# Optimization experiments

Measured on AMD Instinct MI355X. Metric: run time of the kernel, lower is better.

## Reference

```python
"""Hybrid diffusion / flow-matching backbone: DEPTH post-norm (DeepNorm) layers over
latent tokens with an un-noised context prefix that shares the same layer weights.

Each layer: adaLN-modulated input -> one combined input projection whose columns are
split among three parallel head groups
  A  2-D neighbourhood attention (min(8,ROWS) x 16 grid window + all context keys,
     learned per-head 2-D relative position bias),
  B  bidirectional gated linear attention (GLA, chunked, per-direction low-rank
     forget gates; each latent scan starts from the final context state),
  C  grouped-query attention with QK-RMSNorm and 2-D axial rotary positions
     (all latent keys + all context keys in one softmax, 128-query blocks),
concatenated over head groups -> one output projection -> gated DeepNorm residual +
LayerNorm, then an adaLN-modulated SwiGLU FFN sub-layer with the same residual form.
Context tokens are modulated by c_ctx and read only context tokens.

Inputs:  x (BATCH, SEQ, D_MODEL), c (BATCH, D_MODEL), ctx (BATCH, CTX_LEN, D_MODEL),
         c_ctx (D_MODEL,), per-layer parameters stacked over a leading DEPTH axis.
Output:  latent stream (BATCH, SEQ, D_MODEL).
"""
import jax
import jax.numpy as jnp
from jax import lax
import numpy as np

D_MODEL = 1024
BATCH = 16
SEQ = 2048
DEPTH = 2

CTX_LEN = 256
GRID_W = 64
HEAD_DIM = 64

NA_HEADS = 6
NA_WIN_ROWS = 8
NA_WIN_COLS = 16

GLA_HEADS = 4
GLA_DK = 32
GLA_DV = 64
GLA_RANK = 16
GLA_GATE_NORM = 16.0
GLA_CHUNK = 64

GQA_Q_HEADS = 6
GQA_KV_HEADS = 2
GQA_REP = GQA_Q_HEADS // GQA_KV_HEADS
Q_BLOCK = 128
ROPE_THETA = 10000.0
ROPE_AXIS_PAIRS = HEAD_DIM // 4

FFN_HIDDEN = ((8 * D_MODEL + 3 * 256 - 1) // (3 * 256)) * 256

NA_W = NA_HEADS * HEAD_DIM
GLA_KW = GLA_HEADS * GLA_DK
GLA_VW = GLA_HEADS * GLA_DV
GQA_QW = GQA_Q_HEADS * HEAD_DIM
GQA_KVW = GQA_KV_HEADS * HEAD_DIM
MIX_W = NA_W + GLA_VW + GQA_QW
IN_WIDTHS = (NA_W, NA_W, NA_W, GLA_KW, GLA_KW, GLA_VW, GLA_VW, 2 * GLA_RANK, GQA_QW, GQA_KVW, GQA_KVW)
IN_COLS = sum(IN_WIDTHS)
IN_SPLITS = [int(s) for s in np.cumsum(IN_WIDTHS)[:-1]]

DEEPNORM_ALPHA = (2.0 * DEPTH) ** 0.25
DEEPNORM_BETA = (8.0 * DEPTH) ** -0.25
LN_EPS = 1e-5
RMS_EPS = 1e-6


def layer_norm(x, g, b):
    xf = x.astype(jnp.float32)
    mu = jnp.mean(xf, axis=-1, keepdims=True)
    var = jnp.mean(jnp.square(xf - mu), axis=-1, keepdims=True)
    return ((xf - mu) * lax.rsqrt(var + LN_EPS) * g + b).astype(x.dtype)


def rms_norm(x, w):
    xf = x.astype(jnp.float32)
    ms = jnp.mean(jnp.square(xf), axis=-1, keepdims=True)
    return (xf * lax.rsqrt(ms + RMS_EPS) * w).astype(x.dtype)


def modulate(x, shift, scale):
    return x * (1 + scale) + shift


def to_heads(t, n_heads):
    b, n, _ = t.shape
    return t.reshape(b, n, n_heads, -1).transpose(0, 2, 1, 3)


def merge_heads(t):
    b, h, n, d = t.shape
    return t.transpose(0, 2, 1, 3).reshape(b, n, h * d)


def flip_seq(t):
    return jnp.flip(t, axis=2)


def axial_rope_tables(n_tokens):
    t = jnp.arange(n_tokens)
    row = (t // GRID_W).astype(jnp.float32)
    col = (t % GRID_W).astype(jnp.float32)
    inv_freq = ROPE_THETA ** (-jnp.arange(ROPE_AXIS_PAIRS, dtype=jnp.float32) / ROPE_AXIS_PAIRS)
    ang_r = row[:, None] * inv_freq
    ang_c = col[:, None] * inv_freq
    ang = jnp.concatenate([ang_r, ang_r, ang_c, ang_c], axis=-1)
    return jnp.cos(ang), jnp.sin(ang)


def apply_axial_rope(x, cos, sin):
    xf = x.astype(jnp.float32)
    x1, x2, x3, x4 = jnp.split(xf, 4, axis=-1)
    rot = jnp.concatenate([-x2, x1, -x4, x3], axis=-1)
    return (xf * cos + rot * sin).astype(x.dtype)


def context_attention(q, k, v):
    s = jnp.einsum('bgrqd,bgkd->bgrqk', q, k, preferred_element_type=jnp.float32) * (q.shape[-1] ** -0.5)
    p = jax.nn.softmax(s, axis=-1).astype(v.dtype)
    return jnp.einsum('bgrqk,bgkd->bgrqd', p, v)


def neighborhood_attention(q, k, v, k_ctx, v_ctx, rpb):
    B, H, N, d = q.shape
    rows = N // GRID_W
    wr = min(NA_WIN_ROWS, rows)
    scale = d ** -0.5
    qg = q.reshape(B, H, rows, GRID_W, d)
    kg = k.reshape(B, H, rows, GRID_W, d)
    vg = v.reshape(B, H, rows, GRID_W, d)
    cols = jnp.arange(GRID_W)
    col_start = jnp.clip(cols - NA_WIN_COLS // 2, 0, GRID_W - NA_WIN_COLS)
    col_in = (cols[None, :] >= col_start[:, None]) & (cols[None, :] < col_start[:, None] + NA_WIN_COLS)
    dc_idx = jnp.clip(cols[None, :] - cols[:, None], -(NA_WIN_COLS - 1), NA_WIN_COLS - 1) + (NA_WIN_COLS - 1)

    def row_block(r):
        rs = jnp.clip(r - wr // 2, 0, rows - wr)
        q_r = lax.dynamic_index_in_dim(qg, r, axis=2, keepdims=False)
        k_s = lax.dynamic_slice_in_dim(kg, rs, wr, axis=2)
        v_s = lax.dynamic_slice_in_dim(vg, rs, wr, axis=2)
        dr_idx = rs + jnp.arange(wr) - r + (NA_WIN_ROWS - 1)
        bias = rpb[:, dr_idx[None, :, None], dc_idx[:, None, :]]
        s_lat = jnp.einsum('bhqd,bhrkd->bhqrk', q_r, k_s, preferred_element_type=jnp.float32) * scale + bias.astype(jnp.float32)
        s_lat = jnp.where(col_in[:, None, :], s_lat, -jnp.inf).reshape(B, H, GRID_W, wr * GRID_W)
        s_ctx = jnp.einsum('bhqd,bhcd->bhqc', q_r, k_ctx, preferred_element_type=jnp.float32) * scale
        p = jax.nn.softmax(jnp.concatenate([s_lat, s_ctx], axis=-1), axis=-1).astype(v.dtype)
        p_lat = p[..., : wr * GRID_W].reshape(B, H, GRID_W, wr, GRID_W)
        p_ctx = p[..., wr * GRID_W:]
        return jnp.einsum('bhqrk,bhrkd->bhqd', p_lat, v_s) + jnp.einsum('bhqc,bhcd->bhqd', p_ctx, v_ctx)

    o = lax.map(row_block, jnp.arange(rows))
    return o.transpose(1, 2, 0, 3, 4).reshape(B, H, N, d)


def gqa_latent_attention(q, k, v, k_ctx, v_ctx):
    B, G, R, N, d = q.shape
    nb = N // Q_BLOCK
    keys = jnp.concatenate([k, k_ctx], axis=2)
    vals = jnp.concatenate([v, v_ctx], axis=2)
    qb = q.reshape(B, G, R, nb, Q_BLOCK, d).transpose(3, 0, 1, 2, 4, 5)

    def block(q_blk):
        s = jnp.einsum('bgrqd,bgkd->bgrqk', q_blk, keys, preferred_element_type=jnp.float32) * (d ** -0.5)
        p = jax.nn.softmax(s, axis=-1).astype(vals.dtype)
        return jnp.einsum('bgrqk,bgkd->bgrqd', p, vals)

    o = lax.map(block, qb)
    return o.transpose(1, 2, 3, 0, 4, 5).reshape(B, G * R, N, d)


def gla_log_gates(lr, wa2, ba):
    B, N, _ = lr.shape
    z = jnp.einsum('bner,erk->ebnk', lr.reshape(B, N, 2, GLA_RANK), wa2) + ba[:, None, None, :]
    la = jax.nn.log_sigmoid(z.astype(jnp.float32)) / GLA_GATE_NORM
    la = la.reshape(2, B, N, GLA_HEADS, GLA_DK).transpose(0, 1, 3, 2, 4)
    return la[0], la[1]


def gla_chunked(q, k, v, log_a, s0):
    B, H, N, dk = q.shape
    dv = v.shape[-1]
    nc = N // GLA_CHUNK

    def to_chunks(t):
        return t.astype(jnp.float32).reshape(B, H, nc, GLA_CHUNK, t.shape[-1]).transpose(2, 0, 1, 3, 4)

    causal = jnp.tril(jnp.ones((GLA_CHUNK, GLA_CHUNK), dtype=bool))

    def step(S, xs):
        qi, ki, vi, gi = xs
        b = jnp.cumsum(gi, axis=-2)
        b_last = b[..., -1:, :]
        diff = b[..., :, None, :] - b[..., None, :, :]
        decay = jnp.exp(jnp.where(causal[:, :, None], diff, -jnp.inf))
        A = jnp.einsum('bhtd,bhsd,bhtsd->bhts', qi, ki, decay)
        o = jnp.einsum('bhts,bhsv->bhtv', A, vi) + jnp.einsum('bhtd,bhdv->bhtv', qi * jnp.exp(b), S)
        S = jnp.exp(b_last)[..., 0, :, None] * S + jnp.einsum('bhsd,bhsv->bhdv', ki * jnp.exp(b_last - b), vi)
        return S, o

    S, o = lax.scan(step, s0.astype(jnp.float32), (to_chunks(q), to_chunks(k), to_chunks(v), to_chunks(log_a)))
    return o.transpose(1, 2, 0, 3, 4).reshape(B, H, N, dv).astype(v.dtype), S


def gla_final_state(k, v, log_a):
    b = jnp.cumsum(log_a.astype(jnp.float32), axis=2)
    w = jnp.exp(b[:, :, -1:, :] - b)
    return jnp.einsum('bhsd,bhsv->bhdv', k.astype(jnp.float32) * w, v.astype(jnp.float32))


def gla_bidirectional(q, k, v, la_f, la_b, s_f, s_b):
    o_f, s_f_end = gla_chunked(q, k, v, la_f, s_f)
    o_b, s_b_end = gla_chunked(flip_seq(q), flip_seq(k), flip_seq(v), flip_seq(la_b), s_b)
    return o_f + flip_seq(o_b), s_f_end, s_b_end


def gla_output(o, norm_w, g):
    return merge_heads(rms_norm(o, norm_w)) * jax.nn.silu(g)


def token_mixers(u, uc, w_in, rpb, gla_wa2, gla_ba, gla_norm_w, q_norm_w, k_norm_w, rope_cos, rope_sin, ctx_out):
    B, N, _ = u.shape
    (na_q, na_k, na_v, gl_q, gl_k, gl_v, gl_g, gl_lr, ga_q, ga_k, ga_v) = jnp.split(u @ w_in, IN_SPLITS, axis=-1)
    (na_qc, na_kc, na_vc, gl_qc, gl_kc, gl_vc, gl_gc, gl_lrc, ga_qc, ga_kc, ga_vc) = jnp.split(uc @ w_in, IN_SPLITS, axis=-1)

    k_na_c = to_heads(na_kc, NA_HEADS)
    v_na_c = to_heads(na_vc, NA_HEADS)
    o_na = neighborhood_attention(to_heads(na_q, NA_HEADS), to_heads(na_k, NA_HEADS), to_heads(na_v, NA_HEADS), k_na_c, v_na_c, rpb)

    la_f, la_b = gla_log_gates(gl_lr, gla_wa2, gla_ba)
    la_fc, la_bc = gla_log_gates(gl_lrc, gla_wa2, gla_ba)
    k_gl_c = to_heads(gl_kc, GLA_HEADS)
    v_gl_c = to_heads(gl_vc, GLA_HEADS)
    if ctx_out:
        s0 = jnp.zeros((B, GLA_HEADS, GLA_DK, GLA_DV), jnp.float32)
        q_gl_c = to_heads(gl_qc, GLA_HEADS) * GLA_DK ** -0.5
        oc_gl, s_f, s_b = gla_bidirectional(q_gl_c, k_gl_c, v_gl_c, la_fc, la_bc, s0, s0)
    else:
        s_f = gla_final_state(k_gl_c, v_gl_c, la_fc)
        s_b = gla_final_state(flip_seq(k_gl_c), flip_seq(v_gl_c), flip_seq(la_bc))
    o_gl, _, _ = gla_bidirectional(to_heads(gl_q, GLA_HEADS) * GLA_DK ** -0.5, to_heads(gl_k, GLA_HEADS), to_heads(gl_v, GLA_HEADS), la_f, la_b, s_f, s_b)

    q_ga = apply_axial_rope(rms_norm(to_heads(ga_q, GQA_Q_HEADS), q_norm_w), rope_cos, rope_sin)
    k_ga = apply_axial_rope(rms_norm(to_heads(ga_k, GQA_KV_HEADS), k_norm_w), rope_cos, rope_sin)
    k_ga_c = rms_norm(to_heads(ga_kc, GQA_KV_HEADS), k_norm_w)
    v_ga_c = to_heads(ga_vc, GQA_KV_HEADS)
    o_ga = gqa_latent_attention(q_ga.reshape(B, GQA_KV_HEADS, GQA_REP, N, HEAD_DIM), k_ga, to_heads(ga_v, GQA_KV_HEADS), k_ga_c, v_ga_c)

    o = jnp.concatenate([merge_heads(o_na), gla_output(o_gl, gla_norm_w, gl_g), merge_heads(o_ga)], axis=-1)
    if not ctx_out:
        return o, None

    L = uc.shape[1]
    oc_na = context_attention(to_heads(na_qc, NA_HEADS)[:, :, None], k_na_c, v_na_c)[:, :, 0]
    q_ga_c = rms_norm(to_heads(ga_qc, GQA_Q_HEADS), q_norm_w).reshape(B, GQA_KV_HEADS, GQA_REP, L, HEAD_DIM)
    oc_ga = context_attention(q_ga_c, k_ga_c, v_ga_c).reshape(B, GQA_Q_HEADS, L, HEAD_DIM)
    oc = jnp.concatenate([merge_heads(oc_na), gla_output(oc_gl, gla_norm_w, gl_gc), merge_heads(oc_ga)], axis=-1)
    return o, oc


def swiglu(u, w_ffn_in, w_ffn_out):
    a, b = jnp.split(u @ w_ffn_in, 2, axis=-1)
    return (jax.nn.silu(a) * b) @ w_ffn_out


def setup_inputs(seed: int = 0) -> dict:
    key = jax.random.key(seed)
    ks = jax.random.split(key, 20)

    def nrm(k, shape, scale):
        return jax.random.normal(k, shape, jnp.float32) * scale

    L = DEPTH
    return {
        'x': nrm(ks[0], (BATCH, SEQ, D_MODEL), 1.0),
        'c': nrm(ks[1], (BATCH, D_MODEL), 1.0),
        'ctx': nrm(ks[2], (BATCH, CTX_LEN, D_MODEL), 1.0),
        'c_ctx': nrm(ks[3], (D_MODEL,), 1.0),
        'w_ada': nrm(ks[4], (L, D_MODEL, 6 * D_MODEL), 0.5 * D_MODEL ** -0.5),
        'b_ada': nrm(ks[5], (L, 6 * D_MODEL), 0.02),
        'w_in': nrm(ks[6], (L, D_MODEL, IN_COLS), D_MODEL ** -0.5),
        'na_rpb': nrm(ks[7], (L, NA_HEADS, 2 * NA_WIN_ROWS - 1, 2 * NA_WIN_COLS - 1), 0.1),
        'gla_wa2': nrm(ks[8], (L, 2, GLA_RANK, GLA_KW), GLA_RANK ** -0.5),
        'gla_ba': nrm(ks[9], (L, 2, GLA_KW), 0.02),
        'gla_norm_w': 1.0 + nrm(ks[10], (L, GLA_DV), 0.05),
        'gqa_qnorm_w': 1.0 + nrm(ks[11], (L, HEAD_DIM), 0.05),
        'gqa_knorm_w': 1.0 + nrm(ks[12], (L, HEAD_DIM), 0.05),
        'w_out': nrm(ks[13], (L, MIX_W, D_MODEL), DEEPNORM_BETA * MIX_W ** -0.5),
        'ln1_g': 1.0 + nrm(ks[14], (L, D_MODEL), 0.05),
        'ln1_b': nrm(ks[15], (L, D_MODEL), 0.02),
        'w_ffn_in': nrm(ks[16], (L, D_MODEL, 2 * FFN_HIDDEN), D_MODEL ** -0.5),
        'w_ffn_out': nrm(ks[17], (L, FFN_HIDDEN, D_MODEL), DEEPNORM_BETA * FFN_HIDDEN ** -0.5),
        'ln2_g': 1.0 + nrm(ks[18], (L, D_MODEL), 0.05),
        'ln2_b': nrm(ks[19], (L, D_MODEL), 0.02),
    }


def reference(x, c, ctx, c_ctx, w_ada, b_ada, w_in, na_rpb, gla_wa2, gla_ba, gla_norm_w, gqa_qnorm_w, gqa_knorm_w, w_out, ln1_g, ln1_b, w_ffn_in, w_ffn_out, ln2_g, ln2_b):
    rope_cos, rope_sin = axial_rope_tables(x.shape[1])
    silu_c = jax.nn.silu(c)
    silu_cc = jax.nn.silu(c_ctx)
    xc = ctx
    for l in range(DEPTH):
        ctx_out = l < DEPTH - 1
        mod = (silu_c @ w_ada[l] + b_ada[l])[:, None, :]
        mod_c = silu_cc @ w_ada[l] + b_ada[l]
        sh1, sc1, g1, sh2, sc2, g2 = jnp.split(mod, 6, axis=-1)
        sh1c, sc1c, g1c, sh2c, sc2c, g2c = jnp.split(mod_c, 6, axis=-1)

        o, oc = token_mixers(modulate(x, sh1, sc1), modulate(xc, sh1c, sc1c), w_in[l], na_rpb[l], gla_wa2[l], gla_ba[l], gla_norm_w[l], gqa_qnorm_w[l], gqa_knorm_w[l], rope_cos, rope_sin, ctx_out)
        x = layer_norm(DEEPNORM_ALPHA * x + g1 * (o @ w_out[l]), ln1_g[l], ln1_b[l])
        x = layer_norm(DEEPNORM_ALPHA * x + g2 * swiglu(modulate(x, sh2, sc2), w_ffn_in[l], w_ffn_out[l]), ln2_g[l], ln2_b[l])
        if ctx_out:
            xc = layer_norm(DEEPNORM_ALPHA * xc + g1c * (oc @ w_out[l]), ln1_g[l], ln1_b[l])
            xc = layer_norm(DEEPNORM_ALPHA * xc + g2c * swiglu(modulate(xc, sh2c, sc2c), w_ffn_in[l], w_ffn_out[l]), ln2_g[l], ln2_b[l])
    return x
```

## Files before the change

kernel.hip:

```cpp
#include <hip/hip_runtime.h>
#include <hip/hip_cooperative_groups.h>
#include <cstdio>
#include <cstdint>
namespace cg = cooperative_groups;

#ifndef PM
#define PM 0x1ff
#endif
#ifndef DUP
#define DUP 0
#endif
#ifndef ONE_LAUNCH
#define ONE_LAUNCH 1
#endif

typedef unsigned short bf16_t;
typedef short bf16x8 __attribute__((ext_vector_type(8)));
typedef short s16x4 __attribute__((ext_vector_type(4)));
typedef float f32x4 __attribute__((ext_vector_type(4)));
typedef float f32x2 __attribute__((ext_vector_type(2)));
typedef unsigned u32x4 __attribute__((ext_vector_type(4)));
typedef unsigned u32x2 __attribute__((ext_vector_type(2)));
#define DI __device__ __forceinline__

constexpr int NB = 16, NSEQ = 2048, LC = 256, DM = 1024;
constexpr int NLAT = NB * NSEQ;
constexpr int NCTX = NB * LC;
constexpr int NROWS = NLAT + NCTX;
constexpr int PC = 2592;
constexpr int NPAD_IN = 2688;
constexpr int FH = 2816;
constexpr int C_NAQ = 0, C_NAK = 384, C_NAV = 768, C_GLQ = 1152, C_GLK = 1280, C_GLV = 1408, C_GLG = 1664,
              C_GAQ = 1920, C_GAK = 2304, C_GAV = 2432, C_GLR = 2560;
constexpr float ALPHA = 1.41421356237f;
constexpr float LOG2E = 1.44269504089f;
constexpr float QSCALE = 0.125f * LOG2E;

constexpr size_t al256(size_t x) { return (x + 255) & ~(size_t)255; }
constexpr size_t OFF_WTIN = 0;
constexpr size_t OFF_WTOUT = OFF_WTIN + al256((size_t)2 * NPAD_IN * 1024 * 2);
constexpr size_t OFF_WTFI = OFF_WTOUT + al256((size_t)2 * 1024 * 1024 * 2);
constexpr size_t OFF_WTFO = OFF_WTFI + al256((size_t)2 * 5632 * 1024 * 2);
constexpr size_t OFF_MOD = OFF_WTFO + al256((size_t)2 * 1024 * FH * 2);
constexpr size_t OFF_TAB = OFF_MOD + al256((size_t)2 * 17 * 6144 * 4);
constexpr size_t OFF_ROPE = OFF_TAB + al256((size_t)2 * 4 * 17 * 1024 * 4);
constexpr size_t OFF_ST1 = OFF_ROPE + al256((size_t)2 * 64 * 16 * 4);
constexpr size_t OFF_ST2 = OFF_ST1 + al256((size_t)NROWS * 16 * 4);
constexpr size_t OFF_LS = OFF_ST2 + al256((size_t)NROWS * 16 * 4);
constexpr size_t OFF_BL = OFF_LS + al256((size_t)NB * 4 * 2 * 36 * 2048 * 4);
constexpr size_t OFF_CTXY2 = OFF_BL + al256((size_t)NB * 4 * 2 * 36 * 32 * 4);
constexpr size_t OFF_UF = OFF_LS;
constexpr size_t OFF_Y1 = OFF_UF + al256((size_t)NROWS * 1024 * 2);
constexpr size_t OFF_P = OFF_Y1 + al256((size_t)NROWS * 1024 * 4);
constexpr size_t OFF_BAR = OFF_P + al256((size_t)NROWS * FH * 2);
constexpr size_t BAR_BYTES = 16384;
constexpr size_t WS_END = OFF_BAR + BAR_BYTES;

constexpr int SMEM_BYTES = 73728 + 6144;
constexpr int NPHASE = 20;

struct Params {
  const float *x, *c, *ctx, *c_ctx, *w_ada, *b_ada, *w_in, *na_rpb, *gla_wa2, *gla_ba, *gla_norm_w, *qnorm_w, *knorm_w,
      *w_out, *ln1_g, *ln1_b, *w_ffn_in, *w_ffn_out, *ln2_g, *ln2_b;
  float* out;
  char* ws;
  int ph_lo, ph_hi;
};

DI unsigned pack2(float lo, float hi) {
  unsigned r;
  asm("v_cvt_pk_bf16_f32 %0, %1, %2" : "=v"(r) : "v"(lo), "v"(hi));
  return r;
}
DI bf16_t f2bf(float f) { return (bf16_t)(pack2(f, 0.f) & 0xffffu); }
DI float bf2f(unsigned h) { return __uint_as_float(h << 16); }
DI float bflo(unsigned u) { return __uint_as_float(u << 16); }
DI float bfhi(unsigned u) { return __uint_as_float(u & 0xffff0000u); }
DI f32x4 mfma16(bf16x8 a, bf16x8 b, f32x4 c) { return __builtin_amdgcn_mfma_f32_16x16x32_bf16(a, b, c, 0, 0, 0); }
DI float siluf(float x) { return x / (1.f + __expf(-x)); }
DI int tidx() { int t = threadIdx.x; asm volatile("" : "+v"(t)); return t; }
DI float shx(float v, int m) { return __shfl_xor(v, m, 64); }

DI int dest_row(int kind, int n) {
  if (kind == 0) return n < 1920 ? n : (n < 1952 ? n + 640 : n - 32);
  if (kind == 2) { int q = n / FH, hd = n - q * FH; return (hd >> 6) * 128 + ((hd >> 5) & 1) * 64 + q * 32 + (hd & 31); }
  return n;
}

DI void wt_tile(const float* __restrict__ src, int K, int N, int kt, int nt, bf16_t* __restrict__ dst, int dstStride, int kind, char* smem) {
  float* tile = (float*)smem;
  const int tid = tidx(), k0 = kt * 64, n0 = nt * 64;
#pragma unroll 4
  for (int ii = 0; ii < 16; ++ii) {
    int i = (tid >> 6) + 4 * ii, j = tid & 63, n = n0 + j;
    tile[i * 65 + j] = (n < N) ? src[(size_t)(k0 + i) * N + n] : 0.f;
  }
  __syncthreads();
#pragma unroll 4
  for (int ii = 0; ii < 16; ++ii) {
    int jj = (tid >> 6) + 4 * ii, kk = tid & 63, n = n0 + jj;
    if (n < N) dst[((size_t)((k0 + kk) >> 5) * dstStride + dest_row(kind, n)) * 32 + ((k0 + kk) & 31)] = f2bf(tile[kk * 65 + jj]);
  }
}

DI void mod_item(const Params& p, int l, int cgi, char* smem) {
  float* sc = (float*)smem;
  float* red = sc + 17 * 256;
  const int tid = tidx(), col = tid & 31, kg = tid >> 5, n = cgi * 32 + col;
  float acc[17];
#pragma unroll
  for (int r = 0; r < 17; ++r) acc[r] = 0.f;
  const float* w = p.w_ada + (size_t)l * 1024 * 6144 + n;
  for (int kc = 0; kc < 4; ++kc) {
    __syncthreads();
#pragma unroll
    for (int r = 0; r < 17; ++r) {
      float v = (r < 16) ? p.c[r * 1024 + kc * 256 + tid] : p.c_ctx[kc * 256 + tid];
      sc[r * 256 + tid] = siluf(v);
    }
    __syncthreads();
#pragma unroll 4
    for (int kk = 0; kk < 32; ++kk) {
      int kl = kg * 32 + kk;
      float wv = w[(size_t)(kc * 256 + kl) * 6144];
#pragma unroll
      for (int r = 0; r < 17; ++r) acc[r] += sc[r * 256 + kl] * wv;
    }
  }
#pragma unroll
  for (int r = 0; r < 17; ++r) red[(kg * 17 + r) * 32 + col] = acc[r];
  __syncthreads();
  float* MOD = (float*)(p.ws + OFF_MOD);
  for (int o = tid; o < 17 * 32; o += 256) {
    int r = o >> 5, cc = o & 31;
    float s = p.b_ada[l * 6144 + cgi * 32 + cc];
#pragma unroll
    for (int g = 0; g < 8; ++g) s += red[(g * 17 + r) * 32 + cc];
    MOD[((size_t)l * 17 + r) * 6144 + cgi * 32 + cc] = s;
  }
}

DI void phase_prepA(const Params& p, char* smem) {
  const int tid = tidx();
  for (int it = blockIdx.x; it < 6435; it += gridDim.x) {
    __syncthreads();
    if (it < 6048) {
      int l = it / 3024, r = it % 3024;
      if (r < 656) wt_tile(p.w_in + (size_t)l * 1024 * 2592, 1024, 2592, r / 41, r % 41, (bf16_t*)(p.ws + OFF_WTIN) + (size_t)l * NPAD_IN * 1024, NPAD_IN, 0, smem);
      else if (r < 912) { r -= 656; wt_tile(p.w_out + (size_t)l * 1024 * 1024, 1024, 1024, r / 16, r % 16, (bf16_t*)(p.ws + OFF_WTOUT) + (size_t)l * 1024 * 1024, 1024, 1, smem); }
      else if (r < 2320) { r -= 912; wt_tile(p.w_ffn_in + (size_t)l * 1024 * 5632, 1024, 5632, r / 88, r % 88, (bf16_t*)(p.ws + OFF_WTFI) + (size_t)l * 5632 * 1024, 5632, 2, smem); }
      else { r -= 2320; wt_tile(p.w_ffn_out + (size_t)l * FH * 1024, FH, 1024, r / 16, r % 16, (bf16_t*)(p.ws + OFF_WTFO) + (size_t)l * 1024 * FH, 1024, 1, smem); }
    } else if (it < 6050) {
      int l = it - 6048;
      for (int i = tid; i < 32 * 384; i += 256) {
        u32x4* d = (u32x4*)((bf16_t*)(p.ws + OFF_WTIN) + (size_t)l * NPAD_IN * 1024 + ((size_t)(i / 384) * NPAD_IN + 2592) * 32);
        d[i % 384] = (u32x4){0u, 0u, 0u, 0u};
      }
    } else if (it < 6434) {
      int r = it - 6050;
      mod_item(p, r / 192, r % 192, smem);
    } else {
      float* rc = (float*)(p.ws + OFF_ROPE);
      for (int i = tid; i < 1024; i += 256) {
        int pos = i >> 4, f = i & 15;
        float invf = powf(10000.f, -(float)f / 16.f);
        float ang = (float)pos * invf;
        rc[i] = cosf(ang);
        rc[1024 + i] = sinf(ang);
      }
    }
  }
}

DI void phase_prepB(const Params& p) {
  const float* MOD = (const float*)(p.ws + OFF_MOD);
  float* TAB = (float*)(p.ws + OFF_TAB);
  for (int i = blockIdx.x * 256 + tidx(); i < 2 * 17 * 1024; i += gridDim.x * 256) {
    int k = i & 1023, b = (i >> 10) % 17, l = i / (17 * 1024);
    const float* m = MOD + ((size_t)l * 17 + b) * 6144;
    float sh1 = m[k], sc1 = m[1024 + k], sh2 = m[3072 + k], sc2 = m[4096 + k];
    float g0 = (l == 0) ? 1.f : p.ln2_g[k], b0 = (l == 0) ? 0.f : p.ln2_b[k];
    float* t = TAB + (size_t)l * 4 * 17 * 1024 + b * 1024 + k;
    t[0 * 17 * 1024] = g0 * (1.f + sc1);
    t[1 * 17 * 1024] = b0 * (1.f + sc1) + sh1;
    t[2 * 17 * 1024] = p.ln1_g[l * 1024 + k] * (1.f + sc2);
    t[3 * 17 * 1024] = p.ln1_b[l * 1024 + k] * (1.f + sc2) + sh2;
  }
}

DI void row_stats(const float* st, float& mu, float& rs) {
  const f32x4* s4 = (const f32x4*)st;
  f32x4 a = s4[0], b = s4[1], c = s4[2], d = s4[3];
  float S = a.x + a.z + b.x + b.z + c.x + c.z + d.x + d.z;
  float SS = a.y + a.w + b.y + b.w + c.y + c.w + d.y + d.w;
  mu = S * (1.f / 1024.f);
  float var = fmaxf(SS * (1.f / 1024.f) - mu * mu, 0.f);
  rs = rsqrtf(var + 1e-5f);
}

template <int MODE>
DI void gemm_tile(const Params& p, int l, int tm, int tn, char* smem) {
  constexpr int K = (MODE == 3) ? FH : 1024;
  constexpr int NK = K / 32;
  char* As = smem;
  char* Bs = smem + 16384;
  float* red = (float*)(smem + 73728);
  const int tid = tidx(), lane = tid & 63, wid = tid >> 6, wr = wid >> 1, wc = wid & 1, fr = lane & 15, fq = lane >> 4;
  const int row0 = tm * 256;
  const bool lat = row0 < NLAT;
  const int bidx = lat ? row0 / NSEQ : 16;
  float* Y1 = (float*)(p.ws + OFF_Y1);
  float* CTXY2 = (float*)(p.ws + OFF_CTXY2);
  const float* ST1 = (const float*)(p.ws + OFF_ST1);
  const float* ST2 = (const float*)(p.ws + OFF_ST2);
  bf16_t* P = (bf16_t*)(p.ws + OFF_P);
  const float* MOD = (const float*)(p.ws + OFF_MOD) + ((size_t)l * 17 + bidx) * 6144;

  const bf16_t* absrc; int astride;
  if (MODE == 0) { absrc = (const bf16_t*)(p.ws + OFF_Y1) + (size_t)row0 * 32; astride = 32; }
  else if (MODE == 1) { absrc = P + (size_t)row0 * PC; astride = PC; }
  else if (MODE == 2) { absrc = (const bf16_t*)(p.ws + OFF_UF) + (size_t)row0 * 32; astride = 32; }
  else { absrc = P + (size_t)row0 * 32; astride = 32; }
  constexpr int NPADB = (MODE == 0) ? NPAD_IN : (MODE == 2 ? 5632 : 1024);
  const bf16_t* wt;
  if (MODE == 0) wt = (const bf16_t*)(p.ws + OFF_WTIN) + (size_t)l * NPAD_IN * 1024;
  else if (MODE == 1) wt = (const bf16_t*)(p.ws + OFF_WTOUT) + (size_t)l * 1024 * 1024;
  else if (MODE == 2) wt = (const bf16_t*)(p.ws + OFF_WTFI) + (size_t)l * 5632 * 1024;
  else wt = (const bf16_t*)(p.ws + OFF_WTFO) + (size_t)l * 1024 * FH;
  const int prow = lane >> 2, pch = (lane & 3) ^ ((-(prow >> 2)) & 3);
  const bf16_t* asrc_t = absrc + (size_t)(wid * 64 + prow) * astride + pch * 8;
  const bf16_t* bsrc_t = wt + (size_t)(tn * 128 + wid * 32 + prow) * 32 + pch * 8;
  char* adst_t = As + wid * 4096 + lane * 16;
  char* bdst_t = Bs + wid * 2048 + lane * 16;
  auto dma_a = [&](int kt, int buf, int i) __attribute__((always_inline)) {
    size_t kk;
    if (MODE == 1) { kk = kt * 32; if (kk >= 384) kk += 1280; }
    else kk = (size_t)kt * NROWS * 32;
    __builtin_amdgcn_global_load_lds((const unsigned*)(asrc_t + (size_t)i * 16 * astride + kk), (unsigned*)(adst_t + buf * 24576 + i * 1024), 16, 0, 0);
  };
  auto dma_b = [&](int kt, int buf, int i) __attribute__((always_inline)) {
    __builtin_amdgcn_global_load_lds((const unsigned*)(bsrc_t + (size_t)i * 16 * 32 + (size_t)kt * NPADB * 32), (unsigned*)(bdst_t + buf * 24576 + i * 1024), 16, 0, 0);
  };
  auto dma = [&](int kt, int buf) __attribute__((always_inline)) {
#pragma unroll
    for (int i = 0; i < 4; ++i) dma_a(kt, buf, i);
#pragma unroll
    for (int i = 0; i < 2; ++i) dma_b(kt, buf, i);
  };
  const int fpos = (fq ^ ((-(fr >> 2)) & 3)) * 16;

  f32x4 acc[8][4];
#pragma unroll
  for (int m = 0; m < 8; ++m)
#pragma unroll
    for (int n = 0; n < 4; ++n) acc[m][n] = (f32x4){0.f, 0.f, 0.f, 0.f};

  __syncthreads();
  dma(0, 0);
  dma(1, 1);
  asm volatile("s_waitcnt vmcnt(6)" ::: "memory");
  __syncthreads();
  int sc = 0, sn = 2;
  for (int kt = 0; kt < NK; ++kt) {
    const bool pf = kt + 2 < NK;
    {
      bf16x8 af[8], bf[4];
      const char* ab = As + sc * 24576 + (wr * 128 + fr) * 64 + fpos;
      const char* bb = Bs + sc * 24576 + (wc * 64 + fr) * 64 + fpos;
#pragma unroll
      for (int n = 0; n < 4; ++n) bf[n] = *(const bf16x8*)(bb + n * 1024);
#pragma unroll
      for (int m = 0; m < 8; ++m) af[m] = *(const bf16x8*)(ab + m * 1024);
      __builtin_amdgcn_sched_barrier(0);
      if (pf) { dma_a(kt + 2, sn, 0); dma_a(kt + 2, sn, 1); }
      __builtin_amdgcn_sched_barrier(0);
#pragma unroll
      for (int m = 0; m < 2; ++m)
#pragma unroll
        for (int n = 0; n < 4; ++n) acc[m][n] = mfma16(bf[n], af[m], acc[m][n]);
      __builtin_amdgcn_sched_barrier(0);
      if (pf) { dma_a(kt + 2, sn, 2); dma_a(kt + 2, sn, 3); }
      __builtin_amdgcn_sched_barrier(0);
#pragma unroll
      for (int m = 2; m < 4; ++m)
#pragma unroll
        for (int n = 0; n < 4; ++n) acc[m][n] = mfma16(bf[n], af[m], acc[m][n]);
      __builtin_amdgcn_sched_barrier(0);
      if (pf) { dma_b(kt + 2, sn, 0); dma_b(kt + 2, sn, 1); }
      __builtin_amdgcn_sched_barrier(0);
#pragma unroll
      for (int m = 4; m < 8; ++m)
#pragma unroll
        for (int n = 0; n < 4; ++n) acc[m][n] = mfma16(bf[n], af[m], acc[m][n]);
      __builtin_amdgcn_sched_barrier(0);
    }
    if (kt + 2 < NK) asm volatile("s_waitcnt vmcnt(6)" ::: "memory");
    else asm volatile("s_waitcnt vmcnt(0)" ::: "memory");
    __syncthreads();
    sc = (sc == 2) ? 0 : sc + 1;
    sn = (sn == 2) ? 0 : sn + 1;
  }
  if (MODE == 0) {
    const int hs = tn * 2 + wc;
    if (hs > 40) return;
    const bool isq = (hs >= 30 && hs < 36), isk = (hs == 36 || hs == 37);
    if (isq || isk) {
      const float* nw = (isq ? p.qnorm_w : p.knorm_w) + l * 64;
      const float* rc = (const float*)(p.ws + OFF_ROPE);
      float w_[4][4];
#pragma unroll
      for (int n = 0; n < 4; ++n)
#pragma unroll
        for (int j = 0; j < 4; ++j) w_[n][j] = nw[n * 16 + fq * 4 + j];
#pragma unroll
      for (int m = 0; m < 8; ++m) {
        float ss = 0.f;
#pragma unroll
        for (int n = 0; n < 4; ++n)
#pragma unroll
          for (int j = 0; j < 4; ++j) ss += acc[m][n][j] * acc[m][n][j];
        ss += shx(ss, 16); ss += shx(ss, 32);
        float inv = rsqrtf(ss * (1.f / 64.f) + 1e-6f);
#pragma unroll
        for (int n = 0; n < 4; ++n)
#pragma unroll
          for (int j = 0; j < 4; ++j) acc[m][n][j] *= inv * w_[n][j];
        if (lat) {
          int t = (row0 + wr * 128 + m * 16 + fr) & (NSEQ - 1);
          int gr = t >> 6, gc = t & 63;
#pragma unroll
          for (int j = 0; j < 4; ++j) {
            float cr = rc[gr * 16 + fq * 4 + j], sr = rc[1024 + gr * 16 + fq * 4 + j];
            float cc = rc[gc * 16 + fq * 4 + j], sn = rc[1024 + gc * 16 + fq * 4 + j];
            float x1 = acc[m][0][j], x2 = acc[m][1][j], x3 = acc[m][2][j], x4 = acc[m][3][j];
            acc[m][0][j] = x1 * cr - x2 * sr; acc[m][1][j] = x2 * cr + x1 * sr;
            acc[m][2][j] = x3 * cc - x4 * sn; acc[m][3][j] = x4 * cc + x3 * sn;
          }
        }
      }
    }
    float scl = 1.f;
    if (hs < 6 || isq) scl = QSCALE;
    else if (hs == 18 || hs == 19) scl = 0.17677669529663687f;
    const int nmax = (hs == 40) ? 2 : 4;
#pragma unroll
    for (int m = 0; m < 8; ++m) {
      bf16_t* pr = P + (size_t)(row0 + wr * 128 + m * 16 + fr) * PC + hs * 64 + fq * 4;
#pragma unroll
      for (int n = 0; n < 4; ++n) {
        if (n < nmax) {
          u32x2 u; u.x = pack2(acc[m][n][0] * scl, acc[m][n][1] * scl); u.y = pack2(acc[m][n][2] * scl, acc[m][n][3] * scl);
          *(u32x2*)(pr + n * 16) = u;
        }
      }
    }
  } else if (MODE == 2) {
    bf16_t* H = P;
#pragma unroll
    for (int m = 0; m < 8; ++m) {
      bf16_t* hr = H + ((size_t)(tn * 2 + wc) * NROWS + row0 + wr * 128 + m * 16 + fr) * 32 + fq * 4;
#pragma unroll
      for (int n = 0; n < 2; ++n) {
        float h0 = siluf(acc[m][n][0]) * acc[m][n + 2][0], h1 = siluf(acc[m][n][1]) * acc[m][n + 2][1];
        float h2 = siluf(acc[m][n][2]) * acc[m][n + 2][2], h3 = siluf(acc[m][n][3]) * acc[m][n + 2][3];
        u32x2 u; u.x = pack2(h0, h1); u.y = pack2(h2, h3);
        *(u32x2*)(hr + n * 16) = u;
      }
    }
  } else {
    const float* gate = MOD + (MODE == 1 ? 2048 : 5120) + tn * 128 + wc * 64 + fq * 4;
    const float* lng = nullptr; const float* lnb = nullptr; const float* xs; const float* st = nullptr;
    float* dst; float* stout;
    bool doln;
    if (MODE == 1) {
      doln = (l == 1);
      if (l == 0) xs = lat ? p.x + (size_t)row0 * 1024 : p.ctx + (size_t)(row0 - NLAT) * 1024;
      else { xs = p.out + (size_t)row0 * 1024; st = ST2 + (size_t)row0 * 16; lng = p.ln2_g; lnb = p.ln2_b; }
      dst = Y1 + (size_t)row0 * 1024;
      stout = (float*)(p.ws + OFF_ST1) + (size_t)row0 * 16;
    } else {
      doln = true;
      xs = Y1 + (size_t)row0 * 1024; st = ST1 + (size_t)row0 * 16; lng = p.ln1_g + l * 1024; lnb = p.ln1_b + l * 1024;
      dst = lat ? p.out + (size_t)row0 * 1024 : CTXY2 + (size_t)(row0 - NLAT) * 1024;
      stout = (float*)(p.ws + OFF_ST2) + (size_t)row0 * 16;
    }
    const int cb = tn * 128 + wc * 64 + fq * 4;
    float* rst = red + 1024;
    if (doln) { float m_, r_; row_stats(st + (size_t)tid * 16, m_, r_); rst[tid * 2] = m_; rst[tid * 2 + 1] = r_; }
    __syncthreads();
#pragma unroll
    for (int m = 0; m < 8; ++m) {
      const int rl = wr * 128 + m * 16 + fr;
      float rmu = 0.f, rrs = 1.f;
      if (doln) { rmu = rst[rl * 2]; rrs = rst[rl * 2 + 1]; }
      float s_ = 0.f, ss = 0.f;
      const float* xr = xs + (size_t)rl * 1024 + cb;
      float* dr = dst + (size_t)rl * 1024 + cb;
#pragma unroll
      for (int n = 0; n < 4; ++n) {
        const f32x4 gv = *(const f32x4*)(gate + n * 16);
        f32x4 xv = *(const f32x4*)(xr + n * 16);
        if (doln) {
          const f32x4 lg = *(const f32x4*)(lng + cb + n * 16), lb = *(const f32x4*)(lnb + cb + n * 16);
          xv.x = (xv.x - rmu) * rrs * lg.x + lb.x; xv.y = (xv.y - rmu) * rrs * lg.y + lb.y;
          xv.z = (xv.z - rmu) * rrs * lg.z + lb.z; xv.w = (xv.w - rmu) * rrs * lg.w + lb.w;
        }
        f32x4 o;
        o.x = ALPHA * xv.x + gv.x * acc[m][n][0]; o.y = ALPHA * xv.y + gv.y * acc[m][n][1];
        o.z = ALPHA * xv.z + gv.z * acc[m][n][2]; o.w = ALPHA * xv.w + gv.w * acc[m][n][3];
        *(f32x4*)(dr + n * 16) = o;
        s_ += o.x + o.y + o.z + o.w;
        ss += o.x * o.x + o.y * o.y + o.z * o.z + o.w * o.w;
      }
      s_ += shx(s_, 16); s_ += shx(s_, 32);
      ss += shx(ss, 16); ss += shx(ss, 32);
      if (fq == 0) { red[((wr * 2 + wc) * 128 + m * 16 + fr) * 2] = s_; red[((wr * 2 + wc) * 128 + m * 16 + fr) * 2 + 1] = ss; }
      if (m & 1) __builtin_amdgcn_sched_barrier(0);
    }
    __syncthreads();
    {
      int r = tid, w_ = r >> 7, rr = r & 127;
      float s = red[((w_ * 2 + 0) * 128 + rr) * 2] + red[((w_ * 2 + 1) * 128 + rr) * 2];
      float ss = red[((w_ * 2 + 0) * 128 + rr) * 2 + 1] + red[((w_ * 2 + 1) * 128 + rr) * 2 + 1];
      *(f32x2*)(stout + (size_t)r * 16 + tn * 2) = (f32x2){s, ss};
    }
  }
}

template <int MODE>
DI void phase_gemm(const Params& p, int l, char* smem) {
  const int NT = (MODE == 0) ? 21 : (MODE == 2 ? 44 : 8);
  const int MT = (l == 0 || MODE == 0) ? 144 : 128;
  const int vb = (blockIdx.x & 7) * (gridDim.x >> 3) + (blockIdx.x >> 3);
  for (int t = vb; t < MT * NT; t += gridDim.x) gemm_tile<MODE>(p, l, t / NT, t % NT, smem);
}

typedef __attribute__((address_space(3))) s16x4 lds_s16x4;
template <int NH>
DI void attn_item(const Params& p, int qrow0, int qcol, int kcol, int vcol, int lat_row0, int nb_lat, int ctx_row0, int nb_ctx,
                  bool na, int dr0, const float* rpb_h, char* smem, bool dry = false) {
  bf16_t* KV = (bf16_t*)smem;
  float* rpbs = (float*)(KV + 4 * 64 * 72);
  const int tid = tidx(), lane = tid & 63, w = tid >> 6, fr = lane & 15, fq = lane >> 4;
  bf16_t* P = (bf16_t*)(p.ws + OFF_P);
  __syncthreads();
  if (na) for (int i = tid; i < 465; i += 256) rpbs[i] = rpb_h[i] * LOG2E;
  bf16x8 qf[NH][2];
  f32x4 o[NH][4];
  float mrun[NH], lrun[NH];
#pragma unroll
  for (int hh = 0; hh < NH; ++hh) {
    const bf16_t* qp = P + (size_t)(qrow0 + w * 16 + fr) * PC + qcol + hh * 64 + fq * 8;
    qf[hh][0] = *(const bf16x8*)qp; qf[hh][1] = *(const bf16x8*)(qp + 32);
#pragma unroll
    for (int i = 0; i < 4; ++i) o[hh][i] = (f32x4){0.f, 0.f, 0.f, 0.f};
    mrun[hh] = -1e30f; lrun[hh] = 0.f;
  }
  const int nb = nb_lat + nb_ctx;
  u32x4 rk[2], rv[2];
  const int lkey = tid >> 3, ldc = (tid & 7) * 8;
  auto gload = [&](int kb) __attribute__((always_inline)) {
    int rb = kb < nb_lat ? lat_row0 + kb * 64 : ctx_row0 + (kb - nb_lat) * 64;
#pragma unroll
    for (int i = 0; i < 2; ++i) {
      const bf16_t* rp = P + (size_t)(rb + lkey + i * 32) * PC + ldc;
      rk[i] = *(const u32x4*)(rp + kcol);
      rv[i] = *(const u32x4*)(rp + vcol);
    }
  };
  auto lstore = [&](int buf) __attribute__((always_inline)) {
#pragma unroll
    for (int i = 0; i < 2; ++i) {
      bf16_t* d = KV + buf * 2 * 64 * 72 + (lkey + i * 32) * 72 + ldc;
      *(u32x4*)d = rk[i];
      *(u32x4*)(d + 64 * 72) = rv[i];
    }
  };
  const int qj = w * 16 + fr;
  const int cs = min(max(qj - 8, 0), 48);
  gload(0);
  lstore(0);
  __syncthreads();
  for (int kb = 0; kb < nb; ++kb) {
    const bf16_t* Kb = KV + (kb & 1) * 2 * 64 * 72;
    const bf16_t* Vb = Kb + 64 * 72;
    if (kb + 1 < nb) gload(kb + 1);
    const bool msk = na && kb < nb_lat;
    int mt_lo = 0, mt_hi = 3;
    if (msk) { mt_lo = (w >= 2) ? w - 1 : 0; mt_hi = (w <= 1) ? w + 1 : 3; }
    bf16x8 kf[4][2];
#pragma unroll
    for (int mt = 0; mt < 4; ++mt)
      if (mt >= mt_lo && mt <= mt_hi) {
        kf[mt][0] = *(const bf16x8*)(Kb + (mt * 16 + fr) * 72 + fq * 8);
        kf[mt][1] = *(const bf16x8*)(Kb + (mt * 16 + fr) * 72 + 32 + fq * 8);
      }
    bf16x8 pf[NH][2];
#pragma unroll
    for (int hh = 0; hh < NH; ++hh) {
      f32x4 s[4];
#pragma unroll
      for (int mt = 0; mt < 4; ++mt) {
        if (mt >= mt_lo && mt <= mt_hi) {
          s[mt] = mfma16(kf[mt][0], qf[hh][0], (f32x4){0.f, 0.f, 0.f, 0.f});
          s[mt] = mfma16(kf[mt][1], qf[hh][1], s[mt]);
          if (msk) {
#pragma unroll
            for (int j = 0; j < 4; ++j) {
              int kc = mt * 16 + fq * 4 + j;
              bool valid = (kc >= cs) && (kc < cs + 16);
              int bi = min(max(kc - qj, -15), 15);
              s[mt][j] = valid ? s[mt][j] + rpbs[(dr0 + kb) * 31 + bi + 15] : -1e30f;
            }
          }
        } else s[mt] = (f32x4){-1e30f, -1e30f, -1e30f, -1e30f};
      }
      float mx = fmaxf(fmaxf(fmaxf(s[0][0], s[0][1]), fmaxf(s[0][2], s[0][3])), fmaxf(fmaxf(s[1][0], s[1][1]), fmaxf(s[1][2], s[1][3])));
      mx = fmaxf(mx, fmaxf(fmaxf(fmaxf(s[2][0], s[2][1]), fmaxf(s[2][2], s[2][3])), fmaxf(fmaxf(s[3][0], s[3][1]), fmaxf(s[3][2], s[3][3]))));
      mx = fmaxf(mx, shx(mx, 16)); mx = fmaxf(mx, shx(mx, 32));
      const float mnew = fmaxf(mrun[hh], mx);
      if (__builtin_amdgcn_ballot_w64(mnew > mrun[hh]) != 0) {
        const float alpha = __builtin_amdgcn_exp2f(mrun[hh] - mnew);
        mrun[hh] = mnew;
        lrun[hh] *= alpha;
#pragma unroll
        for (int i = 0; i < 4; ++i) { o[hh][i][0] *= alpha; o[hh][i][1] *= alpha; o[hh][i][2] *= alpha; o[hh][i][3] *= alpha; }
      }
      float ps = 0.f;
#pragma unroll
      for (int mt = 0; mt < 4; ++mt)
#pragma unroll
        for (int j = 0; j < 4; ++j) { float e = __builtin_amdgcn_exp2f(s[mt][j] - mnew); s[mt][j] = e; ps += e; }
      lrun[hh] += ps;
#pragma unroll
      for (int kp = 0; kp < 2; ++kp) {
        u32x4 pk;
        pk.x = pack2(s[2 * kp][0], s[2 * kp][1]); pk.y = pack2(s[2 * kp][2], s[2 * kp][3]);
        pk.z = pack2(s[2 * kp + 1][0], s[2 * kp + 1][1]); pk.w = pack2(s[2 * kp + 1][2], s[2 * kp + 1][3]);
        pf[hh][kp] = __builtin_bit_cast(bf16x8, pk);
      }
    }
#pragma unroll
    for (int kp = 0; kp < 2; ++kp) {
      if ((kp == 0 && mt_lo <= 1) || (kp == 1 && mt_hi >= 2)) {
#pragma unroll
        for (int dt = 0; dt < 4; ++dt) {
          const bf16_t* vp = Vb + (kp * 32 + fq * 4 + (fr >> 2)) * 72 + dt * 16 + (fr & 3) * 4;
          s16x4 lo = __builtin_amdgcn_ds_read_tr16_b64_v4i16((lds_s16x4*)vp);
          s16x4 hi = __builtin_amdgcn_ds_read_tr16_b64_v4i16((lds_s16x4*)(vp + 16 * 72));
          bf16x8 vf = __builtin_shufflevector(lo, hi, 0, 1, 2, 3, 4, 5, 6, 7);
#pragma unroll
          for (int hh = 0; hh < NH; ++hh) o[hh][dt] = mfma16(vf, pf[hh][kp], o[hh][dt]);
        }
      }
    }
    if (kb + 1 < nb) lstore((kb + 1) & 1);
    __syncthreads();
  }
#pragma unroll
  for (int hh = 0; hh < NH; ++hh) {
    float lt = lrun[hh];
    lt += shx(lt, 16); lt += shx(lt, 32);
    const float inv = 1.f / lt;
    bf16_t* op = dry ? (bf16_t*)(p.ws + OFF_Y1) + (size_t)((qrow0 + w * 16 + fr) & 16383) * PC + qcol + hh * 64 + fq * 4
                     : P + (size_t)(qrow0 + w * 16 + fr) * PC + qcol + hh * 64 + fq * 4;
#pragma unroll
    for (int dt = 0; dt < 4; ++dt) {
      u32x2 u; u.x = pack2(o[hh][dt][0] * inv, o[hh][dt][1] * inv); u.y = pack2(o[hh][dt][2] * inv, o[hh][dt][3] * inv);
      *(u32x2*)(op + dt * 16) = u;
    }
  }
}

DI float logsig(float z) { return fminf(z, 0.f) - __logf(1.f + __expf(-fabsf(z))); }
DI int chunk_row0(int b, int cidx) { return cidx < 4 ? NLAT + b * LC + cidx * 64 : b * NSEQ + (cidx - 4) * 64; }
DI int chain_pos(int cidx, int dir) { return dir == 0 ? cidx : (cidx < 4 ? 3 - cidx : 39 - cidx); }

DI void gla_gates(const Params& p, int l, int h, int dir, int row0, float* bs, float* lrs, float* was, float* segt) {
  const int tid = tidx();
  const bf16_t* P = (const bf16_t*)(p.ws + OFF_P);
  {
    int s = tid >> 2, r4 = (tid & 3) * 4;
    u32x2 u = *(const u32x2*)(P + (size_t)(row0 + s) * PC + C_GLR + dir * 16 + r4);
    lrs[s * 17 + r4] = bflo(u.x); lrs[s * 17 + r4 + 1] = bfhi(u.x); lrs[s * 17 + r4 + 2] = bflo(u.y); lrs[s * 17 + r4 + 3] = bfhi(u.y);
    for (int i = tid; i < 512; i += 256) was[i] = p.gla_wa2[(((size_t)l * 2 + dir) * 16 + (i >> 5)) * 128 + h * 32 + (i & 31)];
  }
  __syncthreads();
  const int d = tid & 31, sg = tid >> 5;
  const float ba = p.gla_ba[(l * 2 + dir) * 128 + h * 32 + d];
  float la[8];
#pragma unroll
  for (int i = 0; i < 8; ++i) {
    int s = sg * 8 + i;
    float z = ba;
#pragma unroll
    for (int r = 0; r < 16; ++r) z += lrs[s * 17 + r] * was[r * 32 + d];
    la[i] = logsig(z) * (1.f / 16.f);
  }
  if (dir == 0) {
#pragma unroll
    for (int i = 1; i < 8; ++i) la[i] += la[i - 1];
    segt[sg * 32 + d] = la[7];
  } else {
#pragma unroll
    for (int i = 6; i >= 0; --i) la[i] += la[i + 1];
    segt[sg * 32 + d] = la[0];
  }
  __syncthreads();
  float pre = 0.f;
#pragma unroll
  for (int g = 0; g < 8; ++g) {
    float v = segt[g * 32 + d];
    if (dir == 0 ? (g < sg) : (g > sg)) pre += v;
  }
#pragma unroll
  for (int i = 0; i < 8; ++i) bs[(sg * 8 + i) * 33 + d] = la[i] + pre;
  __syncthreads();
}

DI void gla_passA(const Params& p, int l, int item, char* smem) {
  float* bs = (float*)smem;
  float* kw = bs + 64 * 33;
  float* vs = kw + 64 * 32;
  float* lrs = vs + 64 * 64;
  float* was = lrs + 64 * 17;
  float* segt = was + 512;
  const int tid = tidx();
  int dir = item & 1, cidx = (item >> 1) % 36, bh = item / 72, h = bh & 3, b = bh >> 2;
  const int row0 = chunk_row0(b, cidx);
  const bf16_t* P = (const bf16_t*)(p.ws + OFF_P);
  __syncthreads();
  gla_gates(p, l, h, dir, row0, bs, lrs, was, segt);
  {
    int s = tid >> 2, d8 = (tid & 3) * 8;
    u32x4 u = *(const u32x4*)(P + (size_t)(row0 + s) * PC + C_GLK + h * 32 + d8);
    unsigned uu[4] = {u.x, u.y, u.z, u.w};
    const int slast = dir == 0 ? 63 : 0;
#pragma unroll
    for (int e = 0; e < 4; ++e) {
      int d0 = d8 + 2 * e;
      kw[s * 32 + d0] = bflo(uu[e]) * __expf(bs[slast * 33 + d0] - bs[s * 33 + d0]);
      kw[s * 32 + d0 + 1] = bfhi(uu[e]) * __expf(bs[slast * 33 + d0 + 1] - bs[s * 33 + d0 + 1]);
    }
    int v16 = (tid & 3) * 16;
#pragma unroll
    for (int q = 0; q < 2; ++q) {
      u32x4 w = *(const u32x4*)(P + (size_t)(row0 + s) * PC + C_GLV + h * 64 + v16 + q * 8);
      unsigned ww[4] = {w.x, w.y, w.z, w.w};
#pragma unroll
      for (int e = 0; e < 4; ++e) { vs[s * 64 + v16 + q * 8 + 2 * e] = bflo(ww[e]); vs[s * 64 + v16 + q * 8 + 2 * e + 1] = bfhi(ww[e]); }
    }
  }
  __syncthreads();
  const int v = tid & 63, dg = (tid >> 6) * 8;
  float acc[8];
#pragma unroll
  for (int i = 0; i < 8; ++i) acc[i] = 0.f;
  for (int s = 0; s < 64; ++s) {
    float vv = vs[s * 64 + v];
    f32x4 k0 = *(const f32x4*)(kw + s * 32 + dg), k1 = *(const f32x4*)(kw + s * 32 + dg + 4);
    acc[0] += k0.x * vv; acc[1] += k0.y * vv; acc[2] += k0.z * vv; acc[3] += k0.w * vv;
    acc[4] += k1.x * vv; acc[5] += k1.y * vv; acc[6] += k1.z * vv; acc[7] += k1.w * vv;
  }
  const int pos = chain_pos(cidx, dir);
  float* LS = (float*)(p.ws + OFF_LS) + ((size_t)((b * 4 + h) * 2 + dir) * 36 + pos) * 2048;
#pragma unroll
  for (int i = 0; i < 8; ++i) LS[(dg + i) * 64 + v] = acc[i];
  if (tid < 32) {
    float* BL = (float*)(p.ws + OFF_BL) + ((size_t)((b * 4 + h) * 2 + dir) * 36 + pos) * 32;
    BL[tid] = bs[(dir == 0 ? 63 : 0) * 33 + tid];
  }
}

DI void gla_scan(const Params& p, int item) {
  const int tid = tidx();
  const int chain = item >> 3, e = (item & 7) * 256 + tid, d = e >> 6;
  float* LS = (float*)(p.ws + OFF_LS) + (size_t)chain * 36 * 2048 + e;
  const float* BL = (const float*)(p.ws + OFF_BL) + (size_t)chain * 36 * 32 + d;
  float S = 0.f;
#pragma unroll 6
  for (int pos = 0; pos < 36; ++pos) {
    float x = LS[(size_t)pos * 2048], bl = BL[pos * 32];
    LS[(size_t)pos * 2048] = S;
    S = __expf(bl) * S + x;
  }
}

DI void gla_passB(const Params& p, int l, int b, int h, int cidx, char* smem, bool dry = false) {
  float* bs = (float*)smem;
  bf16_t* Qe = (bf16_t*)(bs + 64 * 33);
  bf16_t* Ke = Qe + 64 * 40;
  bf16_t* Vs = Ke + 64 * 40;
  bf16_t* S0 = Vs + 64 * 72;
  float* lrs = (float*)(S0 + 32 * 72);
  float* was = lrs + 64 * 17;
  float* segt = was + 512;
  const int tid = tidx(), lane = tid & 63, w = tid >> 6, fr = lane & 15, fq = lane >> 4;
  const int row0 = chunk_row0(b, cidx);
  bf16_t* P = (bf16_t*)(p.ws + OFF_P);
  f32x4 o[4];
#pragma unroll
  for (int i = 0; i < 4; ++i) o[i] = (f32x4){0.f, 0.f, 0.f, 0.f};
  __syncthreads();
  {
    int s = tid >> 2, v16 = (tid & 3) * 16;
    const bf16_t* vp = P + (size_t)(row0 + s) * PC + C_GLV + h * 64 + v16;
    *(u32x4*)(Vs + s * 72 + v16) = *(const u32x4*)vp;
    *(u32x4*)(Vs + s * 72 + v16 + 8) = *(const u32x4*)(vp + 8);
  }
  for (int dir = 0; dir < 2; ++dir) {
    gla_gates(p, l, h, dir, row0, bs, lrs, was, segt);
    {
      int s = tid >> 2, d8 = (tid & 3) * 8;
      u32x4 uq = *(const u32x4*)(P + (size_t)(row0 + s) * PC + C_GLQ + h * 32 + d8);
      u32x4 uk = *(const u32x4*)(P + (size_t)(row0 + s) * PC + C_GLK + h * 32 + d8);
      u32x4 oq, ok;
#pragma unroll
      for (int e = 0; e < 4; ++e) {
        int d0 = d8 + 2 * e;
        float b0 = bs[s * 33 + d0], b1 = bs[s * 33 + d0 + 1];
        oq[e] = pack2(bflo(uq[e]) * __expf(b0), bfhi(uq[e]) * __expf(b1));
        ok[e] = pack2(bflo(uk[e]) * __expf(-b0), bfhi(uk[e]) * __expf(-b1));
      }
      *(u32x4*)(Qe + s * 40 + d8) = oq;
      *(u32x4*)(Ke + s * 40 + d8) = ok;
      const int pos = chain_pos(cidx, dir);
      const float* LS = (const float*)(p.ws + OFF_LS) + ((size_t)((b * 4 + h) * 2 + dir) * 36 + pos) * 2048;
      int d = tid >> 3, v8 = (tid & 7) * 8;
      f32x4 s0 = *(const f32x4*)(LS + d * 64 + v8), s1 = *(const f32x4*)(LS + d * 64 + v8 + 4);
      u32x4 os;
      os.x = pack2(s0.x, s0.y); os.y = pack2(s0.z, s0.w); os.z = pack2(s1.x, s1.y); os.w = pack2(s1.z, s1.w);
      *(u32x4*)(S0 + d * 72 + v8) = os;
    }
    __syncthreads();
    {
      const bf16x8 qf = *(const bf16x8*)(Qe + (w * 16 + fr) * 40 + fq * 8);
      f32x4 at[4];
#pragma unroll
      for (int mt = 0; mt < 4; ++mt) {
        const bool need = dir == 0 ? (mt <= w) : (mt >= w);
        if (need) {
          const bf16x8 kf = *(const bf16x8*)(Ke + (mt * 16 + fr) * 40 + fq * 8);
          at[mt] = mfma16(kf, qf, (f32x4){0.f, 0.f, 0.f, 0.f});
          if (mt == w) {
#pragma unroll
            for (int j = 0; j < 4; ++j) {
              const int sI = fq * 4 + j;
              const bool keep = dir == 0 ? (sI <= fr) : (sI >= fr);
              at[mt][j] = keep ? at[mt][j] : 0.f;
            }
          }
        } else at[mt] = (f32x4){0.f, 0.f, 0.f, 0.f};
      }
#pragma unroll
      for (int kp = 0; kp < 2; ++kp) {
        const bool needp = dir == 0 ? (2 * kp <= w) : (2 * kp + 1 >= w);
        if (needp) {
          u32x4 pk;
          pk.x = pack2(at[2 * kp][0], at[2 * kp][1]); pk.y = pack2(at[2 * kp][2], at[2 * kp][3]);
          pk.z = pack2(at[2 * kp + 1][0], at[2 * kp + 1][1]); pk.w = pack2(at[2 * kp + 1][2], at[2 * kp + 1][3]);
          const bf16x8 pf = __builtin_bit_cast(bf16x8, pk);
#pragma unroll
          for (int dt = 0; dt < 4; ++dt) {
            const bf16_t* vp = Vs + (kp * 32 + fq * 4 + (fr >> 2)) * 72 + dt * 16 + (fr & 3) * 4;
            s16x4 lo = __builtin_amdgcn_ds_read_tr16_b64_v4i16((lds_s16x4*)vp);
            s16x4 hi = __builtin_amdgcn_ds_read_tr16_b64_v4i16((lds_s16x4*)(vp + 16 * 72));
            bf16x8 vf = __builtin_shufflevector(lo, hi, 0, 1, 2, 3, 4, 5, 6, 7);
            o[dt] = mfma16(vf, pf, o[dt]);
          }
        }
      }
#pragma unroll
      for (int dt = 0; dt < 4; ++dt) {
        const bf16_t* sp = S0 + (fq * 8 + (fr >> 2)) * 72 + dt * 16 + (fr & 3) * 4;
        s16x4 lo = __builtin_amdgcn_ds_read_tr16_b64_v4i16((lds_s16x4*)sp);
        s16x4 hi = __builtin_amdgcn_ds_read_tr16_b64_v4i16((lds_s16x4*)(sp + 4 * 72));
        bf16x8 sf = __builtin_shufflevector(lo, hi, 0, 1, 2, 3, 4, 5, 6, 7);
        o[dt] = mfma16(sf, qf, o[dt]);
      }
    }
    __syncthreads();
  }
  float ss = 0.f;
#pragma unroll
  for (int dt = 0; dt < 4; ++dt) ss += o[dt][0] * o[dt][0] + o[dt][1] * o[dt][1] + o[dt][2] * o[dt][2] + o[dt][3] * o[dt][3];
  ss += shx(ss, 16); ss += shx(ss, 32);
  const float inv = rsqrtf(ss * (1.f / 64.f) + 1e-6f);
#pragma unroll
  for (int dt = 0; dt < 4; ++dt) {
    const f32x4 nw = *(const f32x4*)(p.gla_norm_w + l * 64 + dt * 16 + fq * 4);
    bf16_t* gp = P + (size_t)(row0 + w * 16 + fr) * PC + C_GLG + h * 64 + dt * 16 + fq * 4;
    u32x2 g = *(const u32x2*)gp;
    u32x2 u;
    u.x = pack2(o[dt][0] * inv * nw.x * siluf(bflo(g.x)), o[dt][1] * inv * nw.y * siluf(bfhi(g.x)));
    u.y = pack2(o[dt][2] * inv * nw.z * siluf(bflo(g.y)), o[dt][3] * inv * nw.w * siluf(bfhi(g.y)));
    if (dry) gp = (bf16_t*)(p.ws + OFF_Y1) + (size_t)((row0 + w * 16 + fr) & 16383) * PC + C_GLG + h * 64 + dt * 16 + fq * 4;
    *(u32x2*)gp = u;
  }
}

DI void phase_mixA(const Params& p, int l, char* smem, bool dry = false, int only = 3) {
  const int NGQA = NB * 2 * 32, NGLA = NB * 4 * 36 * 2;
  for (int it = blockIdx.x; it < NGQA + NGLA; it += gridDim.x) {
    if (it < NGQA) {
      if (!(only & 1)) continue;
      int b = it >> 6, rem = it & 63, g = rem >> 5, qt = rem & 31;
      attn_item<3>(p, b * NSEQ + qt * 64, C_GAQ + g * 192, C_GAK + g * 64, C_GAV + g * 64, b * NSEQ, 32, NLAT + b * LC, 4, false, 0, nullptr, smem, dry);
    } else if (only & 2) gla_passA(p, l, it - NGQA, smem);
  }
}
DI void phase_mixS(const Params& p, int l, char* smem, bool dry = false) {
  const int NSC = NB * 4 * 2 * 8, NNA = NB * 6 * 32, NCG = (l == 0) ? NB * 2 * 4 : 0, NCN = (l == 0) ? NB * 6 * 4 : 0;
  for (int it = blockIdx.x; it < NSC + NNA + NCG + NCN; it += gridDim.x) {
    if (it < NSC) {
      if (!dry) gla_scan(p, it);
    } else if (it < NSC + NNA) {
      int i = it - NSC, b = i / 192, rem = i % 192, h = rem >> 5, r = rem & 31;
      int rs = min(max(r - 4, 0), 24);
      attn_item<1>(p, b * NSEQ + r * 64, C_NAQ + h * 64, C_NAK + h * 64, C_NAV + h * 64, b * NSEQ + rs * 64, 8, NLAT + b * LC, 4, true, rs - r + 7,
                   p.na_rpb + ((size_t)l * 6 + h) * 465, smem, dry);
    } else if (it < NSC + NNA + NCG) {
      int i = it - NSC - NNA, b = i >> 3, g = (i >> 2) & 1, qt = i & 3;
      attn_item<3>(p, NLAT + b * LC + qt * 64, C_GAQ + g * 192, C_GAK + g * 64, C_GAV + g * 64, 0, 0, NLAT + b * LC, 4, false, 0, nullptr, smem, dry);
    } else {
      int i = it - NSC - NNA - NCG, b = i / 24, rem = i % 24, h = rem >> 2, qt = rem & 3;
      attn_item<1>(p, NLAT + b * LC + qt * 64, C_NAQ + h * 64, C_NAK + h * 64, C_NAV + h * 64, 0, 0, NLAT + b * LC, 4, false, 0, nullptr, smem, dry);
    }
  }
}
DI void phase_mixB(const Params& p, int l, char* smem, bool dry = false) {
  const int cpl = (l == 0) ? 36 : 32;
  const int NGLB = NB * 4 * cpl;
  for (int it = blockIdx.x; it < NGLB; it += gridDim.x) {
    int cc = it % cpl, bh = it / cpl;
    gla_passB(p, l, bh >> 2, bh & 3, cc + (36 - cpl), smem, dry);
  }
}

DI void phase_final(const Params& p) {
  const int lane = tidx() & 63, w = tidx() >> 6;
  const float* g = p.ln2_g + 1024; const float* bb = p.ln2_b + 1024;
  for (int r = blockIdx.x * 4 + w; r < NLAT; r += gridDim.x * 4) {
    float* row = p.out + (size_t)r * 1024;
    f32x4 v[4];
    float s = 0.f;
#pragma unroll
    for (int i = 0; i < 4; ++i) { v[i] = *(const f32x4*)(row + i * 256 + lane * 4); s += v[i].x + v[i].y + v[i].z + v[i].w; }
#pragma unroll
    for (int m = 1; m < 64; m <<= 1) s += shx(s, m);
    float mu = s * (1.f / 1024.f), ss = 0.f;
#pragma unroll
    for (int i = 0; i < 4; ++i) { float a = v[i].x - mu, b = v[i].y - mu, c = v[i].z - mu, d = v[i].w - mu; ss += a * a + b * b + c * c + d * d; }
#pragma unroll
    for (int m = 1; m < 64; m <<= 1) ss += shx(ss, m);
    float rs = rsqrtf(ss * (1.f / 1024.f) + 1e-5f);
#pragma unroll
    for (int i = 0; i < 4; ++i) {
      f32x4 gg = *(const f32x4*)(g + i * 256 + lane * 4), be = *(const f32x4*)(bb + i * 256 + lane * 4), o;
      o.x = (v[i].x - mu) * rs * gg.x + be.x; o.y = (v[i].y - mu) * rs * gg.y + be.y;
      o.z = (v[i].z - mu) * rs * gg.z + be.z; o.w = (v[i].w - mu) * rs * gg.w + be.w;
      *(f32x4*)(row + i * 256 + lane * 4) = o;
    }
  }
}

DI void phase_uconv(const Params& p, int kind, int l) {
  const int tid = tidx(), lane = tid & 63, w = tid >> 6;
  const int nrows = (kind == 1 && l == 1) ? NLAT : NROWS;
  const float* MODb = (const float*)(p.ws + OFF_MOD);
  const float* TABb = (const float*)(p.ws + OFF_TAB) + (size_t)l * 4 * 17 * 1024;
  for (int r = blockIdx.x * 4 + w; r < nrows; r += gridDim.x * 4) {
    const bool lat = r < NLAT;
    const int b = lat ? r / NSEQ : 16;
    const float* src; const float* st = nullptr; bf16_t* dstb;
    if (kind == 0) {
      if (l == 0) src = lat ? p.x + (size_t)r * 1024 : p.ctx + (size_t)(r - NLAT) * 1024;
      else { src = lat ? p.out + (size_t)r * 1024 : (const float*)(p.ws + OFF_CTXY2) + (size_t)(r - NLAT) * 1024; st = (const float*)(p.ws + OFF_ST2) + (size_t)r * 16; }
      dstb = (bf16_t*)(p.ws + OFF_Y1);
    } else {
      src = (const float*)(p.ws + OFF_Y1) + (size_t)r * 1024; st = (const float*)(p.ws + OFF_ST1) + (size_t)r * 16;
      dstb = (bf16_t*)(p.ws + OFF_UF);
    }
    float mu = 0.f, rs = 1.f;
    if (st) row_stats(st, mu, rs);
    const bool raw = (kind == 0 && l == 0);
    const float* t1 = raw ? MODb + (size_t)b * 6144 + 1024 : TABb + (size_t)(kind * 2) * 17 * 1024 + b * 1024;
    const float* t2 = raw ? MODb + (size_t)b * 6144 : TABb + (size_t)(kind * 2 + 1) * 17 * 1024 + b * 1024;
#pragma unroll
    for (int i = 0; i < 4; ++i) {
      const int k = i * 256 + lane * 4;
      f32x4 v = *(const f32x4*)(src + k), a = *(const f32x4*)(t1 + k), c = *(const f32x4*)(t2 + k);
      if (raw) { a.x += 1.f; a.y += 1.f; a.z += 1.f; a.w += 1.f; }
      u32x2 u;
      u.x = pack2((v.x - mu) * rs * a.x + c.x, (v.y - mu) * rs * a.y + c.y);
      u.y = pack2((v.z - mu) * rs * a.z + c.z, (v.w - mu) * rs * a.w + c.w);
      *(u32x2*)(dstb + ((size_t)(k >> 5) * NROWS + r) * 32 + (k & 31)) = u;
    }
  }
}

#define XB_TMO      128
#define XB_XCNT(j)  (256  + 64 * (j))
#define XB_XSUB(j)  (1280 + 64 * (j))
#define XB_XGEN(j)  (2304 + 64 * (j))
#define XB_TOP      3328
#define XB_TOPGEN   3392
#define XCD_BAR_WORDS 3456
#define XB_SPIN_CAP (1u << 18)
#define LAS __attribute__((address_space(3)))

__device__ __forceinline__ unsigned xb_ld(unsigned* p)              { return __hip_atomic_load(p, __ATOMIC_RELAXED, __HIP_MEMORY_SCOPE_AGENT); }
__device__ __forceinline__ unsigned xb_add(unsigned* p, unsigned v) { return __hip_atomic_fetch_add(p, v, __ATOMIC_RELAXED, __HIP_MEMORY_SCOPE_AGENT); }
__device__ __forceinline__ unsigned xb_xcc_id() { return (unsigned)__builtin_amdgcn_s_getreg((3 << 11) | 20) & 0xFu; }
#define XB_SPIN(cond, bar) do { unsigned _sp = 0; while (cond) { __builtin_amdgcn_s_sleep(1); \
    if ((++_sp & 255u) == 0u) { if (xb_ld(&(bar)[XB_TMO])) break; if (_sp > XB_SPIN_CAP) { atomicAdd(&(bar)[XB_TMO], 1u); break; } } } } while (0)

struct XcdBarrier {
    unsigned* bar; unsigned x;
    volatile LAS unsigned* st;
};

__device__ __forceinline__ XcdBarrier xcd_barrier_post(unsigned* bar, volatile LAS unsigned* st) {
    XcdBarrier b; b.bar = bar; b.x = xb_xcc_id(); b.st = st;
    if (threadIdx.x == 0) (void)xb_add(&bar[XB_XCNT(b.x)], 1u);
    return b;
}
__device__ __forceinline__ void xcd_barrier_complete(unsigned* bar, unsigned x, unsigned& nloc, unsigned& nx) {
    const unsigned G = gridDim.x * gridDim.y * gridDim.z;
    unsigned sum, cnt, mine, sp = 0u;
    for (;;) {
        sum = 0u; cnt = 0u; mine = 0u;
#pragma unroll
        for (unsigned j = 0; j < 16; ++j) { const unsigned c = xb_ld(&bar[XB_XCNT(j)]); sum += c; cnt += (c > 0u) ? 1u : 0u; mine = (j == x) ? c : mine; }
        if (sum == G) break;
        __builtin_amdgcn_s_sleep(1);
        if ((++sp & 255u) == 0u) { if (xb_ld(&bar[XB_TMO])) break; if (sp > XB_SPIN_CAP) { atomicAdd(&bar[XB_TMO], 1u); break; } }
    }
    nloc = mine > 0u ? mine : 1u; nx = cnt > 0u ? cnt : 1u;
}

__device__ __forceinline__ void xcd_barrier(const XcdBarrier& b) {
    asm volatile("s_waitcnt vmcnt(0)" ::: "memory");
    __syncthreads();
    if (threadIdx.x == 0) {
        unsigned* bar = b.bar;
        __builtin_amdgcn_s_waitcnt(0);
        unsigned nloc = b.st[0], nx = b.st[1];
        if (nloc == 0u) { xcd_barrier_complete(bar, b.x, nloc, nx); b.st[0] = nloc; b.st[1] = nx; }
        const unsigned old = xb_add(&bar[XB_XSUB(b.x)], 1u);
        const unsigned gen = old / nloc;
        if (old + 1u == (gen + 1u) * nloc) {
            __builtin_amdgcn_fence(__ATOMIC_RELEASE, "agent");
            asm volatile("s_waitcnt vmcnt(0)" ::: "memory");
            const unsigned og = xb_add(&bar[XB_TOP], 1u);
            const unsigned tg = og / nx;
            if (og + 1u == (tg + 1u) * nx) xb_add(&bar[XB_TOPGEN], 1u);
            else XB_SPIN(xb_ld(&bar[XB_TOPGEN]) == tg, bar);
            __builtin_amdgcn_fence(__ATOMIC_ACQUIRE, "agent");
            xb_add(&bar[XB_XGEN(b.x)], 1u);
            asm volatile("s_waitcnt vmcnt(0)" ::: "memory");
        } else {
            XB_SPIN(xb_ld(&bar[XB_XGEN(b.x)]) == gen, bar);
            __builtin_amdgcn_fence(__ATOMIC_ACQUIRE, "agent");
            asm volatile("s_waitcnt vmcnt(0)" ::: "memory");
        }
    }
    __syncthreads();
}


__global__ void __launch_bounds__(256, 2) mega(Params p) {
  extern __shared__ __attribute__((aligned(16))) char smem[];
  __shared__ uint4 xb_words;
  cg::grid_group grid = cg::this_grid();
  if (p.ph_lo < 0) grid.sync();
  if (threadIdx.x == 0) xb_words = make_uint4(0u, 0u, 0u, 0u);
  __syncthreads();
  XcdBarrier xb = xcd_barrier_post((unsigned*)(p.ws + OFF_BAR), (volatile LAS unsigned*)&xb_words);
  if (DUP & 32) { for (int i = 0; i < 16; ++i) xcd_barrier(xb); }
  for (int ph = p.ph_lo; ph < p.ph_hi; ++ph) {
    if (ph > p.ph_lo) xcd_barrier(xb);
    if (ph == 0) { phase_prepA(p, smem); if (DUP & 8) phase_prepA(p, smem); }
    else if (ph == 1) { phase_prepB(p); phase_uconv(p, 0, 0); }
    else {
      const int l = (ph - 2) / 9, s = (ph - 2) % 9;
      if (s == 0) { phase_gemm<0>(p, l, smem); if (DUP & 1) phase_gemm<0>(p, l, smem); }
      else if (s == 1) { if (DUP & 2) phase_mixA(p, l, smem, true); if (DUP & 64) phase_mixA(p, l, smem, true, 2); phase_mixA(p, l, smem); }
      else if (s == 2) { if (DUP & 4) phase_mixS(p, l, smem, true); phase_mixS(p, l, smem); }
      else if (s == 3) { if (DUP & 128) phase_mixB(p, l, smem, true); phase_mixB(p, l, smem); }
      else if (s == 4) { phase_gemm<1>(p, l, smem); if (DUP & 1) phase_gemm<1>(p, l, smem); }
      else if (s == 5) { phase_uconv(p, 1, l); if (DUP & 16) phase_uconv(p, 1, l); }
      else if (s == 6) { phase_gemm<2>(p, l, smem); if (DUP & 1) phase_gemm<2>(p, l, smem); }
      else if (s == 7) { phase_gemm<3>(p, l, smem); if (DUP & 1) phase_gemm<3>(p, l, smem); }
      else if (l == 0) phase_uconv(p, 0, 1);
      else phase_final(p);
    }
  }
}

extern "C" void kernel_launch(void* const* d_in, const int* in_sizes, int n_in, void* d_out, int out_size, void* d_ws, size_t ws_size,
                              hipStream_t stream) {
  static int grid = 0;
  if (grid == 0) {
    if (n_in != 20 || out_size != NLAT * 1024 || ws_size < WS_END) {
      fprintf(stderr, "kernel_launch: unexpected shapes (n_in %d out %d ws %zu need %zu)\n", n_in, out_size, ws_size, (size_t)WS_END);
      grid = -1; return;
    }
    int dev = 0, cus = 0, per = 0;
    hipGetDevice(&dev);
    hipDeviceGetAttribute(&cus, hipDeviceAttributeMultiprocessorCount, dev);
    hipFuncSetAttribute((const void*)mega, hipFuncAttributeMaxDynamicSharedMemorySize, SMEM_BYTES);
    hipOccupancyMaxActiveBlocksPerMultiprocessor(&per, (const void*)mega, 256, SMEM_BYTES);
    if (per < 1) per = 1;
    if (per > 2) per = 2;
    grid = cus * per;
  }
  if (grid < 0) return;
  if (hipMemsetAsync((char*)d_ws + OFF_BAR, 0, BAR_BYTES, stream) != hipSuccess) { fprintf(stderr, "kernel_launch: memset failed\n"); return; }
  Params p{};
  const float** pp = (const float**)&p;
  for (int i = 0; i < 20; ++i) pp[i] = (const float*)d_in[i];
  p.out = (float*)d_out; p.ws = (char*)d_ws;
#if ONE_LAUNCH
  p.ph_lo = 0; p.ph_hi = NPHASE;
  void* args[] = {&p};
  hipError_t e = hipLaunchCooperativeKernel((const void*)mega, dim3(grid), dim3(256), args, SMEM_BYTES, stream);
  if (e != hipSuccess) fprintf(stderr, "cooperative launch failed: %s (grid %d)\n", hipGetErrorString(e), grid);
#else
  for (int ph = 0; ph < NPHASE; ++ph) {
    p.ph_lo = ph; p.ph_hi = ph + 1;
    hipLaunchKernelGGL(mega, dim3(grid), dim3(256), SMEM_BYTES, stream, p);
  }
#endif
}
```

Measured before the change: 3.871 ms.

## Deepen GEMM LDS pipeline to three stages with register double-buffered fragments

Restructures the GEMM main loop so it prefetches three k-tiles ahead into the triple-buffered LDS. A and B fragments are loaded into registers one step ahead and split across two MFMA halves, so LDS reads overlap with matrix math. It also switches DMA addressing to 32-bit byte offsets and remaps tiles so groups of 8 row tiles share a column tile, for better L2 reuse. Thread index now comes from a wave id plus mbcnt, and new GV/VAR variants support timing probes. The risks are more register pressure under the 2-blocks-per-CU launch bound and subtler wait/barrier ordering.

Result: no change. 3.846 ms (-0.6%).

```diff
diff --git a/kernel.hip b/kernel.hip
--- a/kernel.hip
+++ b/kernel.hip
@@ -6,6 +6,9 @@
 
 #ifndef PM
 #define PM 0x1ff
+#endif
+#ifndef GV
+#define GV 0
 #endif
 #ifndef DUP
 #define DUP 0
@@ -65,6 +68,7 @@
   float* out;
   char* ws;
   int ph_lo, ph_hi;
+  int wave_id, pad_;
 };
 
 DI unsigned pack2(float lo, float hi) {
@@ -78,7 +82,11 @@
 DI float bfhi(unsigned u) { return __uint_as_float(u & 0xffff0000u); }
 DI f32x4 mfma16(bf16x8 a, bf16x8 b, f32x4 c) { return __builtin_amdgcn_mfma_f32_16x16x32_bf16(a, b, c, 0, 0, 0); }
 DI float siluf(float x) { return x / (1.f + __expf(-x)); }
-DI int tidx() { int t = threadIdx.x; asm volatile("" : "+v"(t)); return t; }
+DI int tidx(const Params& p) {
+  int t = (p.wave_id << 6) | (int)__builtin_amdgcn_mbcnt_hi(~0u, __builtin_amdgcn_mbcnt_lo(~0u, 0u));
+  asm volatile("" : "+v"(t));
+  return t;
+}
 DI float shx(float v, int m) { return __shfl_xor(v, m, 64); }
 
 DI int dest_row(int kind, int n) {
@@ -87,9 +95,9 @@
   return n;
 }
 
-DI void wt_tile(const float* __restrict__ src, int K, int N, int kt, int nt, bf16_t* __restrict__ dst, int dstStride, int kind, char* smem) {
+DI void wt_tile(const Params& p, const float* __restrict__ src, int K, int N, int kt, int nt, bf16_t* __restrict__ dst, int dstStride, int kind, char* smem) {
   float* tile = (float*)smem;
-  const int tid = tidx(), k0 = kt * 64, n0 = nt * 64;
+  const int tid = tidx(p), k0 = kt * 64, n0 = nt * 64;
 #pragma unroll 4
   for (int ii = 0; ii < 16; ++ii) {
     int i = (tid >> 6) + 4 * ii, j = tid & 63, n = n0 + j;
@@ -106,7 +114,7 @@
 DI void mod_item(const Params& p, int l, int cgi, char* smem) {
   float* sc = (float*)smem;
   float* red = sc + 17 * 256;
-  const int tid = tidx(), col = tid & 31, kg = tid >> 5, n = cgi * 32 + col;
+  const int tid = tidx(p), col = tid & 31, kg = tid >> 5, n = cgi * 32 + col;
   float acc[17];
 #pragma unroll
   for (int r = 0; r < 17; ++r) acc[r] = 0.f;
@@ -141,15 +149,15 @@
 }
 
 DI void phase_prepA(const Params& p, char* smem) {
-  const int tid = tidx();
+  const int tid = tidx(p);
   for (int it = blockIdx.x; it < 6435; it += gridDim.x) {
     __syncthreads();
     if (it < 6048) {
       int l = it / 3024, r = it % 3024;
-      if (r < 656) wt_tile(p.w_in + (size_t)l * 1024 * 2592, 1024, 2592, r / 41, r % 41, (bf16_t*)(p.ws + OFF_WTIN) + (size_t)l * NPAD_IN * 1024, NPAD_IN, 0, smem);
-      else if (r < 912) { r -= 656; wt_tile(p.w_out + (size_t)l * 1024 * 1024, 1024, 1024, r / 16, r % 16, (bf16_t*)(p.ws + OFF_WTOUT) + (size_t)l * 1024 * 1024, 1024, 1, smem); }
-      else if (r < 2320) { r -= 912; wt_tile(p.w_ffn_in + (size_t)l * 1024 * 5632, 1024, 5632, r / 88, r % 88, (bf16_t*)(p.ws + OFF_WTFI) + (size_t)l * 5632 * 1024, 5632, 2, smem); }
-      else { r -= 2320; wt_tile(p.w_ffn_out + (size_t)l * FH * 1024, FH, 1024, r / 16, r % 16, (bf16_t*)(p.ws + OFF_WTFO) + (size_t)l * 1024 * FH, 1024, 1, smem); }
+      if (r < 656) wt_tile(p, p.w_in + (size_t)l * 1024 * 2592, 1024, 2592, r / 41, r % 41, (bf16_t*)(p.ws + OFF_WTIN) + (size_t)l * NPAD_IN * 1024, NPAD_IN, 0, smem);
+      else if (r < 912) { r -= 656; wt_tile(p, p.w_out + (size_t)l * 1024 * 1024, 1024, 1024, r / 16, r % 16, (bf16_t*)(p.ws + OFF_WTOUT) + (size_t)l * 1024 * 1024, 1024, 1, smem); }
+      else if (r < 2320) { r -= 912; wt_tile(p, p.w_ffn_in + (size_t)l * 1024 * 5632, 1024, 5632, r / 88, r % 88, (bf16_t*)(p.ws + OFF_WTFI) + (size_t)l * 5632 * 1024, 5632, 2, smem); }
+      else { r -= 2320; wt_tile(p, p.w_ffn_out + (size_t)l * FH * 1024, FH, 1024, r / 16, r % 16, (bf16_t*)(p.ws + OFF_WTFO) + (size_t)l * 1024 * FH, 1024, 1, smem); }
     } else if (it < 6050) {
       int l = it - 6048;
       for (int i = tid; i < 32 * 384; i += 256) {
@@ -175,7 +183,7 @@
 DI void phase_prepB(const Params& p) {
   const float* MOD = (const float*)(p.ws + OFF_MOD);
   float* TAB = (float*)(p.ws + OFF_TAB);
-  for (int i = blockIdx.x * 256 + tidx(); i < 2 * 17 * 1024; i += gridDim.x * 256) {
+  for (int i = blockIdx.x * 256 + tidx(p); i < 2 * 17 * 1024; i += gridDim.x * 256) {
     int k = i & 1023, b = (i >> 10) % 17, l = i / (17 * 1024);
     const float* m = MOD + ((size_t)l * 17 + b) * 6144;
     float sh1 = m[k], sc1 = m[1024 + k], sh2 = m[3072 + k], sc2 = m[4096 + k];
@@ -198,14 +206,14 @@
   rs = rsqrtf(var + 1e-5f);
 }
 
-template <int MODE>
+template <int MODE, int VAR = 0>
 DI void gemm_tile(const Params& p, int l, int tm, int tn, char* smem) {
   constexpr int K = (MODE == 3) ? FH : 1024;
   constexpr int NK = K / 32;
   char* As = smem;
   char* Bs = smem + 16384;
   float* red = (float*)(smem + 73728);
-  const int tid = tidx(), lane = tid & 63, wid = tid >> 6, wr = wid >> 1, wc = wid & 1, fr = lane & 15, fq = lane >> 4;
+  const int tid = tidx(p), lane = tid & 63, wid = tid >> 6, wr = wid >> 1, wc = wid & 1, fr = lane & 15, fq = lane >> 4;
   const int row0 = tm * 256;
   const bool lat = row0 < NLAT;
   const int bidx = lat ? row0 / NSEQ : 16;
@@ -228,18 +236,23 @@
   else if (MODE == 2) wt = (const bf16_t*)(p.ws + OFF_WTFI) + (size_t)l * 5632 * 1024;
   else wt = (const bf16_t*)(p.ws + OFF_WTFO) + (size_t)l * 1024 * FH;
   const int prow = lane >> 2, pch = (lane & 3) ^ ((-(prow >> 2)) & 3);
-  const bf16_t* asrc_t = absrc + (size_t)(wid * 64 + prow) * astride + pch * 8;
-  const bf16_t* bsrc_t = wt + (size_t)(tn * 128 + wid * 32 + prow) * 32 + pch * 8;
+  const unsigned aoff = (unsigned)(((wid * 64 + prow) * astride + pch * 8) * 2);
+  const unsigned apiece = (unsigned)(16 * astride * 2);
+  const unsigned boff = (unsigned)(((tn * 128 + wid * 32 + prow) * 32 + pch * 8) * 2);
+  const char* abase0 = (const char*)absrc;
+  const char* bbase0 = (const char*)wt;
   char* adst_t = As + wid * 4096 + lane * 16;
   char* bdst_t = Bs + wid * 2048 + lane * 16;
   auto dma_a = [&](int kt, int buf, int i) __attribute__((always_inline)) {
     size_t kk;
-    if (MODE == 1) { kk = kt * 32; if (kk >= 384) kk += 1280; }
-    else kk = (size_t)kt * NROWS * 32;
-    __builtin_amdgcn_global_load_lds((const unsigned*)(asrc_t + (size_t)i * 16 * astride + kk), (unsigned*)(adst_t + buf * 24576 + i * 1024), 16, 0, 0);
+    if (MODE == 1) { kk = kt * 64; if (kk >= 768) kk += 2560; }
+    else kk = (size_t)kt * NROWS * 64;
+    const char* ub = abase0 + kk;
+    __builtin_amdgcn_global_load_lds((const unsigned*)(ub + (aoff + (unsigned)i * apiece)), (unsigned*)(adst_t + buf * 24576 + i * 1024), 16, 0, 0);
   };
   auto dma_b = [&](int kt, int buf, int i) __attribute__((always_inline)) {
-    __builtin_amdgcn_global_load_lds((const unsigned*)(bsrc_t + (size_t)i * 16 * 32 + (size_t)kt * NPADB * 32), (unsigned*)(bdst_t + buf * 24576 + i * 1024), 16, 0, 0);
+    const char* ub = bbase0 + (size_t)kt * NPADB * 64;
+    __builtin_amdgcn_global_load_lds((const unsigned*)(ub + (boff + (unsigned)i * 1024u)), (unsigned*)(bdst_t + buf * 24576 + i * 1024), 16, 0, 0);
   };
   auto dma = [&](int kt, int buf) __attribute__((always_inline)) {
 #pragma unroll
@@ -258,48 +271,61 @@
   __syncthreads();
   dma(0, 0);
   dma(1, 1);
-  asm volatile("s_waitcnt vmcnt(6)" ::: "memory");
-  __syncthreads();
-  int sc = 0, sn = 2;
+  dma(2, 2);
+  asm volatile("s_waitcnt vmcnt(12)" ::: "memory");
+  __syncthreads();
+  bf16x8 af[8], bfc[4], bfn[4];
+  {
+    const char* ab = As + (wr * 128 + fr) * 64 + fpos;
+    const char* bb = Bs + (wc * 64 + fr) * 64 + fpos;
+#pragma unroll
+    for (int n = 0; n < 4; ++n) bfc[n] = *(const bf16x8*)(bb + n * 1024);
+#pragma unroll
+    for (int m = 0; m < 4; ++m) af[m] = *(const bf16x8*)(ab + m * 1024);
+#pragma unroll
+    for (int n = 0; n < 4; ++n) bfn[n] = bfc[n];
+    __builtin_amdgcn_s_waitcnt(0xC07F);
+  }
+  int sc = 0;
+#pragma unroll 1
   for (int kt = 0; kt < NK; ++kt) {
-    const bool pf = kt + 2 < NK;
+    const int sn = (sc == 2) ? 0 : sc + 1;
     {
-      bf16x8 af[8], bf[4];
       const char* ab = As + sc * 24576 + (wr * 128 + fr) * 64 + fpos;
-      const char* bb = Bs + sc * 24576 + (wc * 64 + fr) * 64 + fpos;
-#pragma unroll
-      for (int n = 0; n < 4; ++n) bf[n] = *(const bf16x8*)(bb + n * 1024);
-#pragma unroll
-      for (int m = 0; m < 8; ++m) af[m] = *(const bf16x8*)(ab + m * 1024);
-      __builtin_amdgcn_sched_barrier(0);
-      if (pf) { dma_a(kt + 2, sn, 0); dma_a(kt + 2, sn, 1); }
-      __builtin_amdgcn_sched_barrier(0);
-#pragma unroll
-      for (int m = 0; m < 2; ++m)
-#pragma unroll
-        for (int n = 0; n < 4; ++n) acc[m][n] = mfma16(bf[n], af[m], acc[m][n]);
-      __builtin_amdgcn_sched_barrier(0);
-      if (pf) { dma_a(kt + 2, sn, 2); dma_a(kt + 2, sn, 3); }
-      __builtin_amdgcn_sched_barrier(0);
-#pragma unroll
-      for (int m = 2; m < 4; ++m)
-#pragma unroll
-        for (int n = 0; n < 4; ++n) acc[m][n] = mfma16(bf[n], af[m], acc[m][n]);
-      __builtin_amdgcn_sched_barrier(0);
-      if (pf) { dma_b(kt + 2, sn, 0); dma_b(kt + 2, sn, 1); }
-      __builtin_amdgcn_sched_barrier(0);
-#pragma unroll
-      for (int m = 4; m < 8; ++m)
-#pragma unroll
-        for (int n = 0; n < 4; ++n) acc[m][n] = mfma16(bf[n], af[m], acc[m][n]);
-      __builtin_amdgcn_sched_barrier(0);
-    }
-    if (kt + 2 < NK) asm volatile("s_waitcnt vmcnt(6)" ::: "memory");
-    else asm volatile("s_waitcnt vmcnt(0)" ::: "memory");
+#pragma unroll
+      for (int m = 4; m < 8; ++m) af[m] = *(const bf16x8*)(ab + m * 1024);
+    }
+    __builtin_amdgcn_sched_barrier(0);
+#pragma unroll
+    for (int m = 0; m < 4; ++m)
+#pragma unroll
+      for (int n = 0; n < 4; ++n) { if (VAR != 2 && VAR != 3) acc[m][n] = mfma16(bfc[n], af[m], acc[m][n]); else asm volatile("" :: "v"(bfc[n]), "v"(af[m])); }
+    __builtin_amdgcn_sched_barrier(0);
+    if (kt + 2 < NK) asm volatile("s_waitcnt vmcnt(6) lgkmcnt(0)" ::: "memory");
+    else asm volatile("s_waitcnt vmcnt(0) lgkmcnt(0)" ::: "memory");
     __syncthreads();
-    sc = (sc == 2) ? 0 : sc + 1;
-    sn = (sn == 2) ? 0 : sn + 1;
-  }
+    if (VAR != 1 && VAR != 3 && kt + 3 < NK) dma(kt + 3, sc);
+    if (kt + 1 < NK) {
+      const char* ab = As + sn * 24576 + (wr * 128 + fr) * 64 + fpos;
+      const char* bb = Bs + sn * 24576 + (wc * 64 + fr) * 64 + fpos;
+#pragma unroll
+      for (int n = 0; n < 4; ++n) bfn[n] = *(const bf16x8*)(bb + n * 1024);
+#pragma unroll
+      for (int m = 0; m < 4; ++m) af[m] = *(const bf16x8*)(ab + m * 1024);
+    }
+    __builtin_amdgcn_sched_barrier(0);
+#pragma unroll
+    for (int m = 4; m < 8; ++m)
+#pragma unroll
+      for (int n = 0; n < 4; ++n) { if (VAR != 2 && VAR != 3) acc[m][n] = mfma16(bfc[n], af[m], acc[m][n]); else asm volatile("" :: "v"(bfc[n]), "v"(af[m])); }
+    __builtin_amdgcn_sched_barrier(0);
+#pragma unroll
+    for (int n = 0; n < 4; ++n) bfc[n] = bfn[n];
+    sc = sn;
+    __builtin_amdgcn_s_waitcnt(0xC07F);
+  }
+  int fr_e = fr;
+  asm volatile("" : "+v"(fr_e));
   if (MODE == 0) {
     const int hs = tn * 2 + wc;
     if (hs > 40) return;
@@ -326,7 +352,7 @@
 #pragma unroll
           for (int j = 0; j < 4; ++j) acc[m][n][j] *= inv * w_[n][j];
         if (lat) {
-          int t = (row0 + wr * 128 + m * 16 + fr) & (NSEQ - 1);
+          int t = (row0 + wr * 128 + m * 16 + fr_e) & (NSEQ - 1);
           int gr = t >> 6, gc = t & 63;
 #pragma unroll
           for (int j = 0; j < 4; ++j) {
@@ -345,7 +371,7 @@
     const int nmax = (hs == 40) ? 2 : 4;
 #pragma unroll
     for (int m = 0; m < 8; ++m) {
-      bf16_t* pr = P + (size_t)(row0 + wr * 128 + m * 16 + fr) * PC + hs * 64 + fq * 4;
+      bf16_t* pr = P + (size_t)(row0 + wr * 128 + m * 16 + fr_e) * PC + hs * 64 + fq * 4;
 #pragma unroll
       for (int n = 0; n < 4; ++n) {
         if (n < nmax) {
@@ -358,7 +384,7 @@
     bf16_t* H = P;
 #pragma unroll
     for (int m = 0; m < 8; ++m) {
-      bf16_t* hr = H + ((size_t)(tn * 2 + wc) * NROWS + row0 + wr * 128 + m * 16 + fr) * 32 + fq * 4;
+      bf16_t* hr = H + ((size_t)(tn * 2 + wc) * NROWS + row0 + wr * 128 + m * 16 + fr_e) * 32 + fq * 4;
 #pragma unroll
       for (int n = 0; n < 2; ++n) {
         float h0 = siluf(acc[m][n][0]) * acc[m][n + 2][0], h1 = siluf(acc[m][n][1]) * acc[m][n + 2][1];
@@ -390,7 +416,7 @@
     __syncthreads();
 #pragma unroll
     for (int m = 0; m < 8; ++m) {
-      const int rl = wr * 128 + m * 16 + fr;
+      const int rl = wr * 128 + m * 16 + fr_e;
       float rmu = 0.f, rrs = 1.f;
       if (doln) { rmu = rst[rl * 2]; rrs = rst[rl * 2 + 1]; }
       float s_ = 0.f, ss = 0.f;
@@ -414,7 +440,7 @@
       }
       s_ += shx(s_, 16); s_ += shx(s_, 32);
       ss += shx(ss, 16); ss += shx(ss, 32);
-      if (fq == 0) { red[((wr * 2 + wc) * 128 + m * 16 + fr) * 2] = s_; red[((wr * 2 + wc) * 128 + m * 16 + fr) * 2 + 1] = ss; }
+      if (fq == 0) { red[((wr * 2 + wc) * 128 + m * 16 + fr_e) * 2] = s_; red[((wr * 2 + wc) * 128 + m * 16 + fr_e) * 2 + 1] = ss; }
       if (m & 1) __builtin_amdgcn_sched_barrier(0);
     }
     __syncthreads();
@@ -427,12 +453,15 @@
   }
 }
 
-template <int MODE>
+template <int MODE, int VAR = 0>
 DI void phase_gemm(const Params& p, int l, char* smem) {
   const int NT = (MODE == 0) ? 21 : (MODE == 2 ? 44 : 8);
   const int MT = (l == 0 || MODE == 0) ? 144 : 128;
   const int vb = (blockIdx.x & 7) * (gridDim.x >> 3) + (blockIdx.x >> 3);
-  for (int t = vb; t < MT * NT; t += gridDim.x) gemm_tile<MODE>(p, l, t / NT, t % NT, smem);
+  for (int t = vb; t < MT * NT; t += gridDim.x) {
+    const int g = t / (8 * NT), r = t - g * 8 * NT;
+    gemm_tile<MODE, VAR>(p, l, g * 8 + (r & 7), r >> 3, smem);
+  }
 }
 
 typedef __attribute__((address_space(3))) s16x4 lds_s16x4;
@@ -441,7 +470,7 @@
                   bool na, int dr0, const float* rpb_h, char* smem, bool dry = false) {
   bf16_t* KV = (bf16_t*)smem;
   float* rpbs = (float*)(KV + 4 * 64 * 72);
-  const int tid = tidx(), lane = tid & 63, w = tid >> 6, fr = lane & 15, fq = lane >> 4;
+  const int tid = tidx(p), lane = tid & 63, w = tid >> 6, fr = lane & 15, fq = lane >> 4;
   bf16_t* P = (bf16_t*)(p.ws + OFF_P);
   __syncthreads();
   if (na) for (int i = tid; i < 465; i += 256) rpbs[i] = rpb_h[i] * LOG2E;
@@ -577,7 +606,7 @@
 DI int chain_pos(int cidx, int dir) { return dir == 0 ? cidx : (cidx < 4 ? 3 - cidx : 39 - cidx); }
 
 DI void gla_gates(const Params& p, int l, int h, int dir, int row0, float* bs, float* lrs, float* was, float* segt) {
-  const int tid = tidx();
+  const int tid = tidx(p);
   const bf16_t* P = (const bf16_t*)(p.ws + OFF_P);
   {
     int s = tid >> 2, r4 = (tid & 3) * 4;
@@ -625,7 +654,7 @@
   float* lrs = vs + 64 * 64;
   float* was = lrs + 64 * 17;
   float* segt = was + 512;
-  const int tid = tidx();
+  const int tid = tidx(p);
   int dir = item & 1, cidx = (item >> 1) % 36, bh = item / 72, h = bh & 3, b = bh >> 2;
   const int row0 = chunk_row0(b, cidx);
   const bf16_t* P = (const bf16_t*)(p.ws + OFF_P);
@@ -673,7 +702,7 @@
 }
 
 DI void gla_scan(const Params& p, int item) {
-  const int tid = tidx();
+  const int tid = tidx(p);
   const int chain = item >> 3, e = (item & 7) * 256 + tid, d = e >> 6;
   float* LS = (float*)(p.ws + OFF_LS) + (size_t)chain * 36 * 2048 + e;
   const float* BL = (const float*)(p.ws + OFF_BL) + (size_t)chain * 36 * 32 + d;
@@ -695,7 +724,7 @@
   float* lrs = (float*)(S0 + 32 * 72);
   float* was = lrs + 64 * 17;
   float* segt = was + 512;
-  const int tid = tidx(), lane = tid & 63, w = tid >> 6, fr = lane & 15, fq = lane >> 4;
+  const int tid = tidx(p), lane = tid & 63, w = tid >> 6, fr = lane & 15, fq = lane >> 4;
   const int row0 = chunk_row0(b, cidx);
   bf16_t* P = (bf16_t*)(p.ws + OFF_P);
   f32x4 o[4];
@@ -838,7 +867,7 @@
 }
 
 DI void phase_final(const Params& p) {
-  const int lane = tidx() & 63, w = tidx() >> 6;
+  const int lane = tidx(p) & 63, w = tidx(p) >> 6;
   const float* g = p.ln2_g + 1024; const float* bb = p.ln2_b + 1024;
   for (int r = blockIdx.x * 4 + w; r < NLAT; r += gridDim.x * 4) {
     float* row = p.out + (size_t)r * 1024;
@@ -865,7 +894,7 @@
 }
 
 DI void phase_uconv(const Params& p, int kind, int l) {
-  const int tid = tidx(), lane = tid & 63, w = tid >> 6;
+  const int tid = tidx(p), lane = tid & 63, w = tid >> 6;
   const int nrows = (kind == 1 && l == 1) ? NLAT : NROWS;
   const float* MODb = (const float*)(p.ws + OFF_MOD);
   const float* TABb = (const float*)(p.ws + OFF_TAB) + (size_t)l * 4 * 17 * 1024;
@@ -969,7 +998,9 @@
 }
 
 
-__global__ void __launch_bounds__(256, 2) mega(Params p) {
+__global__ void __launch_bounds__(256, 2) mega(Params p_in) {
+  Params p = p_in;
+  p.wave_id = __builtin_amdgcn_readfirstlane((int)(threadIdx.x >> 6));
   extern __shared__ __attribute__((aligned(16))) char smem[];
   __shared__ uint4 xb_words;
   cg::grid_group grid = cg::this_grid();
@@ -984,14 +1015,14 @@
     else if (ph == 1) { phase_prepB(p); phase_uconv(p, 0, 0); }
     else {
       const int l = (ph - 2) / 9, s = (ph - 2) % 9;
-      if (s == 0) { phase_gemm<0>(p, l, smem); if (DUP & 1) phase_gemm<0>(p, l, smem); }
+      if (s == 0) { if (DUP & 1) phase_gemm<0, GV>(p, l, smem); phase_gemm<0>(p, l, smem); }
       else if (s == 1) { if (DUP & 2) phase_mixA(p, l, smem, true); if (DUP & 64) phase_mixA(p, l, smem, true, 2); phase_mixA(p, l, smem); }
       else if (s == 2) { if (DUP & 4) phase_mixS(p, l, smem, true); phase_mixS(p, l, smem); }
       else if (s == 3) { if (DUP & 128) phase_mixB(p, l, smem, true); phase_mixB(p, l, smem); }
-      else if (s == 4) { phase_gemm<1>(p, l, smem); if (DUP & 1) phase_gemm<1>(p, l, smem); }
+      else if (s == 4) { if (DUP & 1) phase_gemm<1, GV>(p, l, smem); phase_gemm<1>(p, l, smem); }
       else if (s == 5) { phase_uconv(p, 1, l); if (DUP & 16) phase_uconv(p, 1, l); }
-      else if (s == 6) { phase_gemm<2>(p, l, smem); if (DUP & 1) phase_gemm<2>(p, l, smem); }
-      else if (s == 7) { phase_gemm<3>(p, l, smem); if (DUP & 1) phase_gemm<3>(p, l, smem); }
+      else if (s == 6) { if (DUP & 1) phase_gemm<2, GV>(p, l, smem); phase_gemm<2>(p, l, smem); }
+      else if (s == 7) { if (DUP & 1) phase_gemm<3, GV>(p, l, smem); phase_gemm<3>(p, l, smem); }
       else if (l == 0) phase_uconv(p, 0, 1);
       else phase_final(p);
     }
```
